# Performance work log

Hardware: AMD Instinct MI355X
Metric: run time of the kernel (lower is better)

The kernel has to match this reference:

```python
"""Hybrid bidirectional encoder trunk (2 layers) applied to two request batches with shared weights.

Inputs:  x_prompt (BATCH, SEQ, D_MODEL), x_sample (DEC_BATCH, DEC_SEQ, D_MODEL), plus weights.
Outputs: (y_prompt (BATCH, SEQ, D_MODEL), y_sample (DEC_BATCH, DEC_SEQ, D_MODEL)).

Even layers: one combined input projection -> [2-D neighbourhood attention heads | Fourier (2-D DFT) channel groups]
             -> concatenation -> one output projection, residual add.
Odd layers:  one combined input projection -> differential attention with T5 bucket bias -> per-head RMSNorm
             -> output projection, residual add.
Every layer: pre-RMSNorm SwiGLU FFN with residual add. Final RMSNorm.
"""
import math
import jax, jax.numpy as jnp
from jax import lax

D_MODEL = 4096
BATCH = 2
SEQ = 8192
DEPTH = 2
DEC_BATCH = 4
DEC_SEQ = 2048

HEAD_DIM = 128
GRID_W = 64
NA_HEADS = D_MODEL // 2 // HEAD_DIM
NA_WIDTH = NA_HEADS * HEAD_DIM
NA_ROWS = 8
NA_COLS = 16
FNET_GROUPS = 4
FNET_GROUP_DIM = D_MODEL // 2 // FNET_GROUPS
FNET_WIDTH = FNET_GROUPS * FNET_GROUP_DIM
EVEN_IN = 3 * NA_WIDTH + FNET_WIDTH
DIFF_HEADS = D_MODEL // (2 * HEAD_DIM)
DIFF_WIDTH = DIFF_HEADS * 2 * HEAD_DIM
ODD_IN = 3 * DIFF_WIDTH
Q_BLOCK = 128
T5_BUCKETS = 32
T5_MAX_DIST = 128
FFN_HIDDEN = ((8 * D_MODEL + 3 * 256 - 1) // (3 * 256)) * 256
N_EVEN = (DEPTH + 1) // 2
N_ODD = DEPTH // 2
RMS_EPS = 1e-6
SUBLN_EPS = 1e-5


def rmsnorm(x, g, eps=RMS_EPS):
    xf = x.astype(jnp.float32)
    y = xf * lax.rsqrt(jnp.mean(xf * xf, axis=-1, keepdims=True) + eps)
    return (y * g.astype(jnp.float32)).astype(x.dtype)


def lambda_init_fn(layer):
    return 0.8 - 0.6 * math.exp(-0.3 * layer)


def t5_bucket(rel):
    nb = T5_BUCKETS // 2
    max_exact = nb // 2
    ret = (rel > 0).astype(jnp.int32) * nb
    n = jnp.abs(rel)
    nf = jnp.maximum(n, 1).astype(jnp.float32)
    large = max_exact + (jnp.log(nf / max_exact) / math.log(T5_MAX_DIST / max_exact)
                         * (nb - max_exact)).astype(jnp.int32)
    large = jnp.minimum(large, nb - 1)
    return ret + jnp.where(n < max_exact, n, large)


def neighbourhood_attention(q, k, v, rpb):
    B, S, H, d = q.shape
    rows = S // GRID_W
    kh = min(NA_ROWS, rows)
    kw = NA_COLS
    qg = q.reshape(B, rows, GRID_W, H, d).transpose(1, 0, 2, 3, 4)
    kg = k.reshape(B, rows, GRID_W, H, d)
    vg = v.reshape(B, rows, GRID_W, H, d)
    row_ids = jnp.arange(rows, dtype=jnp.int32)
    row_start = jnp.clip(row_ids - kh // 2, 0, rows - kh)
    col_ids = jnp.arange(GRID_W, dtype=jnp.int32)
    col_start = jnp.clip(col_ids - kw // 2, 0, GRID_W - kw)
    col_idx = col_start[:, None] + jnp.arange(kw, dtype=jnp.int32)[None, :]
    col_bias_idx = col_idx - col_ids[:, None] + (NA_COLS - 1)
    scale = HEAD_DIM ** -0.5

    def row_block(args):
        q_row, r, rs = args
        k_rows = lax.dynamic_slice_in_dim(kg, rs, kh, axis=1)
        v_rows = lax.dynamic_slice_in_dim(vg, rs, kh, axis=1)
        k_win = k_rows[:, :, col_idx]
        v_win = v_rows[:, :, col_idx]
        s = jnp.einsum('bchd,bicjhd->bhcij', q_row, k_win,
                       preferred_element_type=jnp.float32) * scale
        dr = rs + jnp.arange(kh, dtype=jnp.int32) - r + (NA_ROWS - 1)
        bias = rpb[:, dr][:, :, col_bias_idx]
        s = s + jnp.transpose(bias, (0, 2, 1, 3)).astype(jnp.float32)[None]
        p = jax.nn.softmax(s.reshape(B, H, GRID_W, kh * kw), axis=-1)
        p = p.reshape(B, H, GRID_W, kh, kw).astype(v.dtype)
        return jnp.einsum('bhcij,bicjhe->bche', p, v_win)

    out = lax.map(row_block, (qg, row_ids, row_start))
    return out.transpose(1, 0, 2, 3, 4).reshape(B, S, H, d)


def fourier_mix(u):
    B, S, _ = u.shape
    ug = u.reshape(B, S, FNET_GROUPS, FNET_GROUP_DIM).astype(jnp.float32)
    f = jnp.fft.fft2(ug, axes=(1, 3), norm='ortho')
    return jnp.real(f).astype(u.dtype).reshape(B, S, FNET_WIDTH)


def differential_attention(q1, q2, k1, k2, v, t5_bias, lam):
    B, S, H, d = q1.shape
    nblk = S // Q_BLOCK
    qb1 = q1.reshape(B, nblk, Q_BLOCK, H, d).transpose(1, 0, 2, 3, 4)
    qb2 = q2.reshape(B, nblk, Q_BLOCK, H, d).transpose(1, 0, 2, 3, 4)
    starts = jnp.arange(nblk, dtype=jnp.int32) * Q_BLOCK
    kpos = jnp.arange(S, dtype=jnp.int32)
    scale = HEAD_DIM ** -0.5

    def block(args):
        qa, qb, start = args
        qpos = start + jnp.arange(Q_BLOCK, dtype=jnp.int32)
        bias = t5_bias[t5_bucket(kpos[None, :] - qpos[:, None])]
        bias = jnp.transpose(bias, (2, 0, 1)).astype(jnp.float32)[None]
        s1 = jnp.einsum('bqhd,bkhd->bhqk', qa, k1, preferred_element_type=jnp.float32) * scale + bias
        s2 = jnp.einsum('bqhd,bkhd->bhqk', qb, k2, preferred_element_type=jnp.float32) * scale + bias
        p = jax.nn.softmax(s1, axis=-1) - lam * jax.nn.softmax(s2, axis=-1)
        return jnp.einsum('bhqk,bkhe->bqhe', p.astype(v.dtype), v)

    out = lax.map(block, (qb1, qb2, starts))
    return out.transpose(1, 0, 2, 3, 4).reshape(B, S, H, 2 * d)


def trunk(x, norm_mix, norm_ffn, w_in_even, rpb_na, w_out_even, w_in_odd,
          lambda_q1, lambda_k1, lambda_q2, lambda_k2, subln_w, w_out_odd, t5_bias,
          w_gate, w_up, w_down, norm_final):
    B, S, _ = x.shape
    for layer in range(DEPTH):
        h = rmsnorm(x, norm_mix[layer])
        if layer % 2 == 0:
            e = layer // 2
            proj = h @ w_in_even[e]
            qa = proj[..., :NA_WIDTH].reshape(B, S, NA_HEADS, HEAD_DIM)
            ka = proj[..., NA_WIDTH:2 * NA_WIDTH].reshape(B, S, NA_HEADS, HEAD_DIM)
            va = proj[..., 2 * NA_WIDTH:3 * NA_WIDTH].reshape(B, S, NA_HEADS, HEAD_DIM)
            ub = proj[..., 3 * NA_WIDTH:]
            oa = neighbourhood_attention(qa, ka, va, rpb_na[e]).reshape(B, S, NA_WIDTH)
            ob = fourier_mix(ub)
            x = x + jnp.concatenate([oa, ob], axis=-1) @ w_out_even[e]
        else:
            o = layer // 2
            proj = h @ w_in_odd[o]
            q = proj[..., :DIFF_WIDTH].reshape(B, S, DIFF_HEADS, 2, HEAD_DIM)
            k = proj[..., DIFF_WIDTH:2 * DIFF_WIDTH].reshape(B, S, DIFF_HEADS, 2, HEAD_DIM)
            v = proj[..., 2 * DIFF_WIDTH:].reshape(B, S, DIFF_HEADS, 2 * HEAD_DIM)
            lam_init = lambda_init_fn(layer)
            lam = (jnp.exp(jnp.sum(lambda_q1[o].astype(jnp.float32) * lambda_k1[o].astype(jnp.float32)))
                   - jnp.exp(jnp.sum(lambda_q2[o].astype(jnp.float32) * lambda_k2[o].astype(jnp.float32)))
                   + lam_init)
            att = differential_attention(q[..., 0, :], q[..., 1, :], k[..., 0, :], k[..., 1, :],
                                         v, t5_bias, lam)
            att = rmsnorm(att, subln_w[o], eps=SUBLN_EPS) * (1.0 - lam_init)
            x = x + att.reshape(B, S, DIFF_WIDTH) @ w_out_odd[o]
        h = rmsnorm(x, norm_ffn[layer])
        x = x + (jax.nn.silu(h @ w_gate[layer]) * (h @ w_up[layer])) @ w_down[layer]
    return rmsnorm(x, norm_final)


def setup_inputs(seed: int = 0) -> dict:
    key = jax.random.key(seed)
    ks = jax.random.split(key, 20)
    f32 = jnp.float32

    def nrm(k, shape, scale):
        return jax.random.normal(k, shape, f32) * scale

    return {
        'x_prompt': nrm(ks[0], (BATCH, SEQ, D_MODEL), 1.0),
        'x_sample': nrm(ks[1], (DEC_BATCH, DEC_SEQ, D_MODEL), 1.0),
        'norm_mix': 1.0 + nrm(ks[2], (DEPTH, D_MODEL), 0.01),
        'norm_ffn': 1.0 + nrm(ks[3], (DEPTH, D_MODEL), 0.01),
        'w_in_even': nrm(ks[4], (N_EVEN, D_MODEL, EVEN_IN), D_MODEL ** -0.5),
        'rpb_na': nrm(ks[5], (N_EVEN, NA_HEADS, 2 * NA_ROWS - 1, 2 * NA_COLS - 1), 0.1),
        'w_out_even': nrm(ks[6], (N_EVEN, NA_WIDTH + FNET_WIDTH, D_MODEL), (NA_WIDTH + FNET_WIDTH) ** -0.5),
        'w_in_odd': nrm(ks[7], (N_ODD, D_MODEL, ODD_IN), D_MODEL ** -0.5),
        'lambda_q1': nrm(ks[8], (N_ODD, HEAD_DIM), 0.1),
        'lambda_k1': nrm(ks[9], (N_ODD, HEAD_DIM), 0.1),
        'lambda_q2': nrm(ks[10], (N_ODD, HEAD_DIM), 0.1),
        'lambda_k2': nrm(ks[11], (N_ODD, HEAD_DIM), 0.1),
        'subln_w': 1.0 + nrm(ks[12], (N_ODD, 2 * HEAD_DIM), 0.01),
        'w_out_odd': nrm(ks[13], (N_ODD, DIFF_WIDTH, D_MODEL), DIFF_WIDTH ** -0.5),
        't5_bias': nrm(ks[14], (T5_BUCKETS, DIFF_HEADS), 0.1),
        'w_gate': nrm(ks[15], (DEPTH, D_MODEL, FFN_HIDDEN), D_MODEL ** -0.5),
        'w_up': nrm(ks[16], (DEPTH, D_MODEL, FFN_HIDDEN), D_MODEL ** -0.5),
        'w_down': nrm(ks[17], (DEPTH, FFN_HIDDEN, D_MODEL), FFN_HIDDEN ** -0.5),
        'norm_final': 1.0 + nrm(ks[18], (D_MODEL,), 0.01),
    }


def reference(x_prompt, x_sample, norm_mix, norm_ffn, w_in_even, rpb_na, w_out_even, w_in_odd,
              lambda_q1, lambda_k1, lambda_q2, lambda_k2, subln_w, w_out_odd, t5_bias,
              w_gate, w_up, w_down, norm_final):
    y_prompt = trunk(x_prompt, norm_mix, norm_ffn, w_in_even, rpb_na, w_out_even, w_in_odd,
                     lambda_q1, lambda_k1, lambda_q2, lambda_k2, subln_w, w_out_odd, t5_bias,
                     w_gate, w_up, w_down, norm_final)
    y_sample = trunk(x_sample, norm_mix, norm_ffn, w_in_even, rpb_na, w_out_even, w_in_odd,
                     lambda_q1, lambda_k1, lambda_q2, lambda_k2, subln_w, w_out_odd, t5_bias,
                     w_gate, w_up, w_down, norm_final)
    return (y_prompt, y_sample)
```

## Files before the change

### kernel.hip

```cpp
#include <hip/hip_runtime.h>
#include <cstdio>
#include <cstdint>

#define GAS __attribute__((address_space(1)))
#define LAS __attribute__((address_space(3)))
typedef unsigned short bf16;
typedef short bf16x8 __attribute__((ext_vector_type(8)));
typedef short s16x4 __attribute__((ext_vector_type(4)));
typedef float f32x4 __attribute__((ext_vector_type(4)));
typedef float f32x16 __attribute__((ext_vector_type(16)));
typedef unsigned u32x4 __attribute__((ext_vector_type(4)));
typedef unsigned u32x2 __attribute__((ext_vector_type(2)));

constexpr int DM = 4096, NTOK = 24576, NTOK_P = 16384, FF = 11008;
constexpr int EVEN_IN = 8192, ODD_IN = 12288;
constexpr float RMS_EPS = 1e-6f, SUBLN_EPS = 1e-5f;
constexpr float LOG2E = 1.4426950408889634f;
constexpr float ATT_C = 0.088388347648318440f * LOG2E;
constexpr float LAM_INIT = 0.35550906759f;

constexpr size_t MiB = 1u << 20;
constexpr size_t WS_CTL = 0, CTL_ZERO_BYTES = 1 * MiB;
constexpr size_t WS_WIE = 2 * MiB, WS_WOE = 66 * MiB, WS_WIO = 98 * MiB, WS_WOO = 194 * MiB;
constexpr size_t WS_WGU0 = 226 * MiB, WS_WGU1 = 398 * MiB, WS_WD0 = 570 * MiB, WS_WD1 = 656 * MiB;
constexpr size_t WS_XB = 742 * MiB, WS_MIX = 934 * MiB, WS_PROJ = 1126 * MiB, WS_VT = WS_PROJ + 384 * MiB, WS_END = 1702 * MiB;
constexpr size_t DO_A8 = 0, DO_A2 = 256 * MiB, DO_FC = 272 * MiB;
constexpr int CW_BAR = 4096;
constexpr int CW_LAM = 64;
constexpr size_t CTL_SSQ = 65536;
static_assert(CTL_SSQ + 5 * (size_t)NTOK * 4 <= CTL_ZERO_BYTES, "ctl");

constexpr int RING_BYTES = 131072;
constexpr int EX_OFF = RING_BYTES, EX_MISC = EX_OFF, EX_WS = EX_OFF + 256, EX_TAB = EX_OFF + 2304;
constexpr int LDS_BYTES = 147456;

#define LDS_WAIT() asm volatile("s_waitcnt lgkmcnt(0)" ::: "memory")
#define VM_WAIT() asm volatile("s_waitcnt vmcnt(0)" ::: "memory")
#define SBAR() __builtin_amdgcn_sched_barrier(0)

__device__ __forceinline__ unsigned cvt_pk_bf16(float lo, float hi) { unsigned r; asm volatile("v_cvt_pk_bf16_f32 %0, %1, %2" : "=v"(r) : "v"(lo), "v"(hi)); return r; }

#define XB_TMO      128
#define XB_XCNT(j)  (256  + 64 * (j))
#define XB_XSUB(j)  (1280 + 64 * (j))
#define XB_XGEN(j)  (2304 + 64 * (j))
#define XB_TOP      3328
#define XB_TOPGEN   3392
#define XCD_BAR_WORDS 3456
#define XB_SPIN_CAP (1u << 20)
__device__ __forceinline__ unsigned xb_ld(unsigned* p)              { return __hip_atomic_load(p, __ATOMIC_RELAXED, __HIP_MEMORY_SCOPE_AGENT); }
__device__ __forceinline__ unsigned xb_add(unsigned* p, unsigned v) { return __hip_atomic_fetch_add(p, v, __ATOMIC_RELAXED, __HIP_MEMORY_SCOPE_AGENT); }
__device__ __forceinline__ unsigned xb_xcc_id() { return (unsigned)__builtin_amdgcn_s_getreg((3 << 11) | 20) & 0xFu; }
#define XB_SPIN(cond, bar) do { unsigned _sp = 0; while (cond) { __builtin_amdgcn_s_sleep(1); \
    if ((++_sp & 255u) == 0u) { if (xb_ld(&(bar)[XB_TMO])) break; if (_sp > XB_SPIN_CAP) { atomicAdd(&(bar)[XB_TMO], 1u); break; } } } } while (0)
struct XcdBarrier { unsigned* bar; unsigned x; volatile LAS unsigned* st; };
__device__ __forceinline__ XcdBarrier xcd_barrier_post(unsigned* bar, volatile LAS unsigned* st) {
    XcdBarrier b; b.bar = bar; b.x = xb_xcc_id(); b.st = st;
    if (threadIdx.x == 0) (void)xb_add(&bar[XB_XCNT(b.x)], 1u);
    return b;
}
__device__ __forceinline__ void xcd_barrier_complete(unsigned* bar, unsigned x, unsigned& nloc, unsigned& nx) {
    const unsigned G = gridDim.x * gridDim.y * gridDim.z;
    unsigned sum, cnt, mine, sp = 0u;
    for (;;) {
        sum = 0u; cnt = 0u; mine = 0u;
#pragma unroll
        for (unsigned j = 0; j < 16; ++j) { const unsigned c = xb_ld(&bar[XB_XCNT(j)]); sum += c; cnt += (c > 0u) ? 1u : 0u; mine = (j == x) ? c : mine; }
        if (sum == G) break;
        __builtin_amdgcn_s_sleep(1);
        if ((++sp & 255u) == 0u) { if (xb_ld(&bar[XB_TMO])) break; if (sp > XB_SPIN_CAP) { atomicAdd(&bar[XB_TMO], 1u); break; } }
    }
    nloc = mine > 0u ? mine : 1u; nx = cnt > 0u ? cnt : 1u;
}
__device__ __forceinline__ void xcd_barrier(const XcdBarrier& b) {
    asm volatile("s_waitcnt vmcnt(0)" ::: "memory");
    __syncthreads();
    if (threadIdx.x == 0) {
        unsigned* bar = b.bar;
        __builtin_amdgcn_s_waitcnt(0);
        unsigned nloc = b.st[0], nx = b.st[1];
        if (nloc == 0u) { xcd_barrier_complete(bar, b.x, nloc, nx); b.st[0] = nloc; b.st[1] = nx; }
        const unsigned old = xb_add(&bar[XB_XSUB(b.x)], 1u);
        const unsigned gen = old / nloc;
        if (old + 1u == (gen + 1u) * nloc) {
            __builtin_amdgcn_fence(__ATOMIC_RELEASE, "agent");
            asm volatile("s_waitcnt vmcnt(0)" ::: "memory");
            const unsigned og = xb_add(&bar[XB_TOP], 1u);
            const unsigned tg = og / nx;
            if (og + 1u == (tg + 1u) * nx) xb_add(&bar[XB_TOPGEN], 1u);
            else XB_SPIN(xb_ld(&bar[XB_TOPGEN]) == tg, bar);
            __builtin_amdgcn_fence(__ATOMIC_ACQUIRE, "agent");
            xb_add(&bar[XB_XGEN(b.x)], 1u);
            asm volatile("s_waitcnt vmcnt(0)" ::: "memory");
        } else {
            XB_SPIN(xb_ld(&bar[XB_XGEN(b.x)]) == gen, bar);
            __builtin_amdgcn_fence(__ATOMIC_ACQUIRE, "agent");
            asm volatile("s_waitcnt vmcnt(0)" ::: "memory");
        }
    }
    __syncthreads();
}

__device__ __forceinline__ int lane_id_opaque() { int l = (int)__builtin_amdgcn_mbcnt_hi(~0u, __builtin_amdgcn_mbcnt_lo(~0u, 0u)); asm volatile("" : "+v"(l)); return l & 63; }

namespace gm {
constexpr int BM = 256, BK = 64, HALF = 128, HTB = HALF * BK * 2, NXCD = 8, WGM = 8;
__host__ __device__ __forceinline__ int lds_byte(int r, int c) { const int st = (r >> 4) * 2 + (c >> 5), rr = r & 15, cc = c & 31, ob = rr * 64 + cc * 2; return st * 1024 + (ob ^ (((ob >> 9) & 1) << 5)); }
__host__ __device__ __forceinline__ void stage_rc(int b, int& R, int& C) { const int st = b / 1024, sb = b % 1024, swz = sb ^ (((sb >> 9) & 1) << 5); R = (st >> 1) * 16 + swz / 64; C = (st & 1) * 32 + (swz % 64) / 2; }
__host__ __device__ __forceinline__ int perm32(int rho) { const int n = rho >> 4, i = rho & 15; return 8 * (i >> 2) + 4 * n + (i & 3); }

struct Unit { const char* A; const char* B; char* C; int ldc; int row0; int col0; };

struct GridOrder {
    int nM, nN, nwg, G, c; const char* A; const char* B; char* C; size_t atile, btile; int ldc, esz;
    __device__ __forceinline__ void init(int M, int N, int G_, int c_, const void* A_, size_t lda_bytes, const void* B_, size_t ldb_bytes, void* C_, int ldc_, int esz_) {
        nM = M / BM; nN = N / BM; nwg = nM * nN; G = G_; c = c_; A = (const char*)A_; B = (const char*)B_; C = (char*)C_; atile = lda_bytes * BM; btile = ldb_bytes * BM; ldc = ldc_; esz = esz_; }
    __device__ __forceinline__ bool next(int i, Unit& u) const {
        const long L = (long)i * G + c; if (L >= nwg) return false;
        int wgid = (int)L; { const int q = nwg / NXCD, r = nwg % NXCD, xcd = wgid % NXCD, off = wgid / NXCD; wgid = (xcd < r ? xcd * (q + 1) : r * (q + 1) + (xcd - r) * q) + off; }
        const int nig = WGM * nN, gid = wgid / nig, fm = gid * WGM, gsz = (nM - fm) < WGM ? (nM - fm) : WGM;
        const int pm = fm + ((wgid % nig) % gsz), pn = (wgid % nig) / gsz;
        u.A = A + (size_t)pm * atile; u.B = B + (size_t)pn * btile; u.row0 = pm * BM; u.col0 = pn * BM; u.ldc = ldc;
        u.C = C + ((size_t)u.row0 * ldc + u.col0) * esz; return true;
    }
};

struct EpiBf16 {
    static constexpr bool PERM = true;
    const float* ssq; float scale;
    __device__ __forceinline__ void operator()(const f32x4 (&acc)[2][2][4][2], const Unit& u, int wr, int wc, int fr, int fq) const {
        bf16* base = (bf16*)u.C + wc * 32 + 8 * fq;
#pragma unroll
        for (int ai = 0; ai < 2; ++ai)
#pragma unroll
            for (int m = 0; m < 4; ++m) { const int r = ai * HALF + wr * 64 + m * 16 + fr;
                float s = scale; if (ssq) s *= __builtin_amdgcn_rsqf(ssq[u.row0 + r] * (1.0f / DM) + RMS_EPS);
                bf16* rowp = base + (size_t)r * u.ldc;
#pragma unroll
                for (int bj = 0; bj < 2; ++bj) { const f32x4 v0 = acc[ai][bj][m][0] * s, v1 = acc[ai][bj][m][1] * s;
                    u32x4 w; w.x = cvt_pk_bf16(v0[0], v0[1]); w.y = cvt_pk_bf16(v0[2], v0[3]); w.z = cvt_pk_bf16(v1[0], v1[1]); w.w = cvt_pk_bf16(v1[2], v1[3]);
                    *(u32x4*)(rowp + bj * HALF) = w; } }
    }
};
struct EpiSwiglu {
    static constexpr bool PERM = true;
    const float* ssq; bf16* H;
    __device__ __forceinline__ void operator()(const f32x4 (&acc)[2][2][4][2], const Unit& u, int wr, int wc, int fr, int fq) const {
        bf16* base = H + (size_t)u.row0 * FF + (u.col0 >> 1) + wc * 32 + 8 * fq;
#pragma unroll
        for (int ai = 0; ai < 2; ++ai)
#pragma unroll
            for (int m = 0; m < 4; ++m) { const int r = ai * HALF + wr * 64 + m * 16 + fr;
                const float s = __builtin_amdgcn_rsqf(ssq[u.row0 + r] * (1.0f / DM) + RMS_EPS);
                float hv[8];
#pragma unroll
                for (int n = 0; n < 2; ++n)
#pragma unroll
                    for (int j = 0; j < 4; ++j) { const float g = acc[ai][0][m][n][j] * s, up = acc[ai][1][m][n][j] * s;
                        const float e = __builtin_amdgcn_exp2f(-g * LOG2E); hv[n * 4 + j] = g * __builtin_amdgcn_rcpf(1.0f + e) * up; }
                u32x4 w; w.x = cvt_pk_bf16(hv[0], hv[1]); w.y = cvt_pk_bf16(hv[2], hv[3]); w.z = cvt_pk_bf16(hv[4], hv[5]); w.w = cvt_pk_bf16(hv[6], hv[7]);
                *(u32x4*)(base + (size_t)r * FF) = w; }
    }
};
struct EpiResid {
    static constexpr bool PERM = false;
    const float* xp; const float* xs; int from_input;
    float* X; bf16* XB; float* ssq; int write_xb;
    __device__ __forceinline__ void operator()(const f32x4 (&acc)[2][2][4][2], const Unit& u, int wr, int wc, int fr, int fq) const {
        const float* rbase = from_input ? (u.row0 < NTOK_P ? xp + (size_t)u.row0 * DM : xs + (size_t)(u.row0 - NTOK_P) * DM) : X + (size_t)u.row0 * DM;
        const int c0 = u.col0 + wc * 32 + 4 * fq;
#pragma unroll
        for (int ai = 0; ai < 2; ++ai)
#pragma unroll
            for (int m = 0; m < 4; ++m) { const int r = ai * HALF + wr * 64 + m * 16 + fr; const size_t off = (size_t)r * DM + c0;
                float s = 0.f;
#pragma unroll
                for (int bj = 0; bj < 2; ++bj)
#pragma unroll
                    for (int n = 0; n < 2; ++n) { const f32x4 rv = *(const f32x4*)(rbase + off + bj * HALF + n * 16); const f32x4 v = rv + acc[ai][bj][m][n];
                        *(f32x4*)(X + (size_t)u.row0 * DM + off + bj * HALF + n * 16) = v;
                        s += (v[0] * v[0] + v[1] * v[1]) + (v[2] * v[2] + v[3] * v[3]);
                        if (write_xb) { u32x2 w; w.x = cvt_pk_bf16(v[0], v[1]); w.y = cvt_pk_bf16(v[2], v[3]); *(u32x2*)(XB + (size_t)u.row0 * DM + off + bj * HALF + n * 16) = w; } }
                s += __shfl_xor(s, 16); s += __shfl_xor(s, 32);
                if (fq == 0) unsafeAtomicAdd(ssq + u.row0 + r, s);
                asm volatile("" ::: "memory"); }
    }
};

template <class Epi, class Sched>
__device__ __forceinline__ void gemm_phase(LAS unsigned char* lds, const int wave, const int K, const int lda, const int ldb, const Sched& S, const Epi& E) {
    const int lane = lane_id_opaque(), wid = wave, tid = wid * 64 + lane, wr = wid >> 2, wc = wid & 3, fr = lane & 15, fq = lane >> 4;
    const int nt = K / BK;
    unsigned voffA[2], voffB[2];
#pragma unroll
    for (int i = 0; i < 2; ++i) { int R, C; stage_rc(tid * 16 + i * 8192, R, C); const int Rb = Epi::PERM ? ((R & ~31) + perm32(R & 31)) : R;
        voffA[i] = (unsigned)(R * lda + C) * 2u; voffB[i] = (unsigned)(Rb * ldb + C) * 2u; }
    const size_t kstep = (size_t)(BK * 2);
    const size_t hstepA = (size_t)HALF * lda * 2, hstepB = (size_t)HALF * ldb * 2;
    const unsigned ldsw = (unsigned)wid * 1024u;
    const int aoff = lds_byte(wr * 64 + fr, fq * 8), boff = lds_byte(wc * 32 + fr, fq * 8);
#define PG8_SA(b, h) (((b) * 2 + (h)) * HTB)
#define PG8_SB(b, h) ((4 + (b) * 2 + (h)) * HTB)
#define PG8_STAGE(bufoff, gbase, voff) do { _Pragma("unroll") for (int _i = 0; _i < 2; ++_i) \
        __builtin_amdgcn_global_load_lds((const unsigned*)((const char*)(gbase) + (voff)[_i]), (LAS unsigned*)(lds + (bufoff) + ldsw + _i * 8192), 16, 0, 0); } while (0)
#define PG8_LDA(dst, b, h) do { _Pragma("unroll") for (int m = 0; m < 4; ++m) _Pragma("unroll") for (int k = 0; k < 2; ++k) dst[m][k] = *(const LAS bf16x8*)(lds + PG8_SA(b, h) + aoff + m * 2048 + k * 1024); } while (0)
#define PG8_LDB(dst, b, h) do { _Pragma("unroll") for (int n = 0; n < 2; ++n) _Pragma("unroll") for (int k = 0; k < 2; ++k) dst[n][k] = *(const LAS bf16x8*)(lds + PG8_SB(b, h) + boff + n * 2048 + k * 1024); } while (0)
#define PG8_MMA(ai, bj, At, Bt) do { __builtin_amdgcn_s_setprio(1); _Pragma("unroll") for (int m = 0; m < 4; ++m) _Pragma("unroll") for (int n = 0; n < 2; ++n) _Pragma("unroll") for (int k = 0; k < 2; ++k) \
        acc[ai][bj][m][n] = __builtin_amdgcn_mfma_f32_16x16x32_bf16(Bt[n][k], At[m][k], acc[ai][bj][m][n], 0, 0, 0); __builtin_amdgcn_s_setprio(0); } while (0)
#define PG8_WAIT_V(n) asm volatile("s_waitcnt vmcnt(" #n ")" ::: "memory")
#define PG8_WAIT_L(n) asm volatile("s_waitcnt lgkmcnt(" #n ")" ::: "memory")
#define PG8_BAR __builtin_amdgcn_s_barrier()
#define PG8_SCHED __builtin_amdgcn_sched_barrier(0)
    Unit cur, nxt; int ui = 0;
    if (!S.next(0, cur)) return;
    f32x4 acc[2][2][4][2];
#pragma unroll
    for (int a = 0; a < 2; ++a)
#pragma unroll
        for (int b = 0; b < 2; ++b)
#pragma unroll
            for (int m = 0; m < 4; ++m)
#pragma unroll
                for (int n = 0; n < 2; ++n) acc[a][b][m][n] = (f32x4){0.f, 0.f, 0.f, 0.f};
    bf16x8 At[4][2], B0[2][2], B1[2][2];
    const char* cA = cur.A; const char* cB = cur.B;
    PG8_STAGE(PG8_SB(0, 0), cB, voffB); PG8_STAGE(PG8_SB(0, 1), cB + hstepB, voffB); PG8_STAGE(PG8_SA(0, 0), cA, voffA); PG8_STAGE(PG8_SA(0, 1), cA + hstepA, voffA);
    if (wr == 1) PG8_BAR;
    PG8_WAIT_V(2); PG8_BAR;
    PG8_STAGE(PG8_SB(1, 0), cB + kstep, voffB); PG8_STAGE(PG8_SA(1, 0), cA + kstep, voffA); PG8_STAGE(PG8_SB(1, 1), cB + hstepB + kstep, voffB);
    PG8_WAIT_V(6); PG8_BAR;
    for (;;) {
        const bool has_next = S.next(ui + 1, nxt);
        const char* nA = has_next ? nxt.A : cA; const char* nB = has_next ? nxt.B : cB;
        for (int t = 0; t < nt; t += 2) {
            const bool last = (t == nt - 2);
            const char* a1 = cA + (size_t)(t + 1) * kstep;
            const char* a2 = last ? nA : cA + (size_t)(t + 2) * kstep; const char* b2 = last ? nB : cB + (size_t)(t + 2) * kstep;
            const char* a3 = a2 + kstep; const char* b3 = b2 + kstep;
            PG8_LDB(B0, 0, 0); PG8_LDB(B1, 0, 1); PG8_SCHED; PG8_LDA(At, 0, 0); PG8_STAGE(PG8_SA(1, 1), a1 + hstepA, voffA);
            PG8_WAIT_V(8); PG8_WAIT_L(0); PG8_BAR; PG8_MMA(0, 0, At, B0); PG8_MMA(0, 1, At, B1); PG8_BAR; PG8_SCHED;
            PG8_LDA(At, 0, 1); PG8_STAGE(PG8_SB(0, 0), b2, voffB); PG8_STAGE(PG8_SB(0, 1), b2 + hstepB, voffB); PG8_STAGE(PG8_SA(0, 0), a2, voffA);
            PG8_WAIT_V(8); PG8_WAIT_L(0); PG8_BAR; PG8_MMA(1, 0, At, B0); PG8_MMA(1, 1, At, B1); PG8_BAR; PG8_SCHED;
            PG8_LDB(B0, 1, 0); PG8_LDB(B1, 1, 1); PG8_SCHED; PG8_LDA(At, 1, 0); PG8_STAGE(PG8_SA(0, 1), a2 + hstepA, voffA);
            PG8_WAIT_V(8); PG8_WAIT_L(0); PG8_BAR; PG8_MMA(0, 0, At, B0); PG8_MMA(0, 1, At, B1); PG8_BAR; PG8_SCHED;
            PG8_LDA(At, 1, 1); PG8_STAGE(PG8_SB(1, 0), b3, voffB); PG8_STAGE(PG8_SB(1, 1), b3 + hstepB, voffB); PG8_STAGE(PG8_SA(1, 0), a3, voffA);
            PG8_WAIT_V(8); PG8_WAIT_L(0); PG8_BAR; PG8_MMA(1, 0, At, B0); PG8_MMA(1, 1, At, B1); PG8_BAR; PG8_SCHED;
        }
        if (wr == 0) PG8_BAR;
        E(acc, cur, wr, wc, fr, fq);
        if (!has_next) break;
#pragma unroll
        for (int a = 0; a < 2; ++a)
#pragma unroll
            for (int b = 0; b < 2; ++b)
#pragma unroll
                for (int m = 0; m < 4; ++m)
#pragma unroll
                    for (int n = 0; n < 2; ++n) acc[a][b][m][n] = (f32x4){0.f, 0.f, 0.f, 0.f};
        cur = nxt; cA = nA; cB = nB; ++ui;
        if (wr == 1) PG8_BAR;
    }
    PG8_WAIT_V(0);
    PG8_BAR;
#undef PG8_SA
#undef PG8_SB
#undef PG8_STAGE
#undef PG8_LDA
#undef PG8_LDB
#undef PG8_MMA
#undef PG8_WAIT_V
#undef PG8_WAIT_L
#undef PG8_BAR
#undef PG8_SCHED
}
}

struct Frame {
    LAS unsigned char* lds;
    int wave, vcu, G;
};
struct SeqInfo { int row0, S; };
__device__ __forceinline__ SeqInfo seq_info(int q) { SeqInfo s; if (q < 2) { s.row0 = q * 8192; s.S = 8192; } else { s.row0 = NTOK_P + (q - 2) * 2048; s.S = 2048; } return s; }

__device__ __forceinline__ float wave_sum(float v) {
#pragma unroll
    for (int o = 1; o < 64; o <<= 1) v += __shfl_xor(v, o);
    return v;
}

__device__ __forceinline__ void p0_item(const float* W, int K, int N, const float* g, bf16* WT, int k0, int n0, int drow0, LAS float* scr, int lane) {
    const int n4 = (lane & 7) * 4;
#pragma unroll
    for (int i = 0; i < 8; ++i) { const int kk = (lane >> 3) + 8 * i;
        f32x4 v = *(const f32x4*)(W + (size_t)(k0 + kk) * N + n0 + n4);
        if (g) v = v * g[k0 + kk];
        scr[kk * 33 + n4 + 0] = v[0]; scr[kk * 33 + n4 + 1] = v[1]; scr[kk * 33 + n4 + 2] = v[2]; scr[kk * 33 + n4 + 3] = v[3]; }
    LDS_WAIT(); asm volatile("" ::: "memory");
    const int c = lane & 7;
#pragma unroll
    for (int j = 0; j < 4; ++j) { const int n = (lane >> 3) + 8 * j; const LAS float* s = scr + (8 * c) * 33 + n;
        u32x4 o; o.x = cvt_pk_bf16(s[0 * 33], s[1 * 33]); o.y = cvt_pk_bf16(s[2 * 33], s[3 * 33]); o.z = cvt_pk_bf16(s[4 * 33], s[5 * 33]); o.w = cvt_pk_bf16(s[6 * 33], s[7 * 33]);
        *(u32x4*)(WT + (size_t)(drow0 + n) * K + k0 + 8 * c) = o; }
    LDS_WAIT(); asm volatile("" ::: "memory");
}
struct WJob { const float* W; const float* g; bf16* WT; int K, N, mode; };

#define KSWZ(row, colB) ((row) * 256 + ((colB) ^ (((row) & 7) << 4)))
__device__ __forceinline__ int crow(int r, int hi) { return (r & 3) + 8 * (r >> 2) + 4 * hi; }
__device__ __forceinline__ int swap23(int k) { return (k & ~0xC) | ((k & 4) << 1) | ((k & 8) >> 1); }
__device__ __forceinline__ int v_rd_base(int lane) { return ((lane & 3) << 3) | (((lane >> 2) & 3) << 6) | (((lane >> 4) & 1) << 5) | (((lane >> 5) & 1) << 8); }
template <int OFF> __device__ __forceinline__ s16x4 tr_read(unsigned vb) {
    s16x4 r; asm volatile("ds_read_b64_tr_b16 %0, %1 offset:%2" : "=&v"(r) : "v"(vb), "i"(OFF) : "memory"); return r;
}
__device__ __forceinline__ void qkt(f32x16& p0, f32x16& p1, const LAS unsigned char* Ks, const bf16x8 (&qr)[8], int r32, int hi) {
    p0 = (f32x16){0.f, 0.f, 0.f, 0.f, 0.f, 0.f, 0.f, 0.f, 0.f, 0.f, 0.f, 0.f, 0.f, 0.f, 0.f, 0.f}; p1 = p0;
    const LAS unsigned char* k0p = Ks + r32 * 256; const LAS unsigned char* k1p = Ks + (32 + r32) * 256; const int sw = (r32 & 7) << 4;
    bf16x8 a0 = *(const LAS bf16x8*)(k0p + ((hi * 16) ^ sw)), a1 = *(const LAS bf16x8*)(k1p + ((hi * 16) ^ sw));
#pragma unroll
    for (int d0 = 0; d0 < 8; ++d0) {
        bf16x8 n0 = a0, n1 = a1;
        if (d0 < 7) { const int cb = ((d0 + 1) * 32 + hi * 16) ^ sw; n0 = *(const LAS bf16x8*)(k0p + cb); n1 = *(const LAS bf16x8*)(k1p + cb); }
        p0 = __builtin_amdgcn_mfma_f32_32x32x16_bf16(a0, qr[d0], p0, 0, 0, 0);
        p1 = __builtin_amdgcn_mfma_f32_32x32x16_bf16(a1, qr[d0], p1, 0, 0, 0);
        a0 = n0; a1 = n1;
        SBAR();
    }
}
template <int D0, int NCB> __device__ __forceinline__ void pv_one(f32x16& od, unsigned vb, bf16x8 pa0, bf16x8 pa1, bf16x8 pa2, bf16x8 pa3) {
#define VRO(ks, half) (D0 * 512 + (ks) * (NCB * 1024) + (half) * (NCB * 512))
    const s16x4 l0 = tr_read<VRO(0, 0)>(vb), h0 = tr_read<VRO(0, 1)>(vb), l1 = tr_read<VRO(1, 0)>(vb), h1 = tr_read<VRO(1, 1)>(vb);
    const s16x4 l2 = tr_read<VRO(2, 0)>(vb), h2 = tr_read<VRO(2, 1)>(vb), l3 = tr_read<VRO(3, 0)>(vb), h3 = tr_read<VRO(3, 1)>(vb);
#undef VRO
    asm volatile("s_waitcnt lgkmcnt(0)" ::: "memory"); SBAR();
#define PK(L, H) (bf16x8){L[0], L[1], L[2], L[3], H[0], H[1], H[2], H[3]}
    od = __builtin_amdgcn_mfma_f32_32x32x16_bf16(pa0, PK(l0, h0), od, 0, 0, 0);
    od = __builtin_amdgcn_mfma_f32_32x32x16_bf16(pa1, PK(l1, h1), od, 0, 0, 0);
    od = __builtin_amdgcn_mfma_f32_32x32x16_bf16(pa2, PK(l2, h2), od, 0, 0, 0);
    od = __builtin_amdgcn_mfma_f32_32x32x16_bf16(pa3, PK(l3, h3), od, 0, 0, 0);
#undef PK
}
__device__ __forceinline__ void softmax_tile(f32x16& p0, f32x16& p1, float& m_reg, float& l_reg, float& alpha, bf16x8& pa0, bf16x8& pa1, bf16x8& pa2, bf16x8& pa3) {
    float pmax = p0[0];
#pragma unroll
    for (int r = 1; r < 16; ++r) pmax = fmaxf(pmax, p0[r]);
#pragma unroll
    for (int r = 0; r < 16; ++r) pmax = fmaxf(pmax, p1[r]);
    { auto rr = __builtin_amdgcn_permlane32_swap(__float_as_uint(pmax), __float_as_uint(pmax), false, false);
      pmax = fmaxf(__uint_as_float(rr[0]), __uint_as_float(rr[1])); }
    const float mn = fmaxf(m_reg, pmax);
    alpha = __builtin_amdgcn_exp2f(m_reg - mn); m_reg = mn;
#pragma unroll
    for (int r = 0; r < 16; ++r) p0[r] = __builtin_amdgcn_exp2f(p0[r] - mn);
#pragma unroll
    for (int r = 0; r < 16; ++r) p1[r] = __builtin_amdgcn_exp2f(p1[r] - mn);
    float ps = 0.f;
#pragma unroll
    for (int r = 0; r < 16; ++r) ps += p0[r];
#pragma unroll
    for (int r = 0; r < 16; ++r) ps += p1[r];
    { auto rr = __builtin_amdgcn_permlane32_swap(__float_as_uint(ps), __float_as_uint(ps), false, false);
      ps = __uint_as_float(rr[0]) + __uint_as_float(rr[1]); }
    l_reg = l_reg * alpha + ps;
#define PK4(P, BASE, OUT) do { unsigned a0 = cvt_pk_bf16(P[BASE + 0], P[BASE + 1]), a1 = cvt_pk_bf16(P[BASE + 2], P[BASE + 3]);   \
    unsigned b0 = cvt_pk_bf16(P[BASE + 4], P[BASE + 5]), b1 = cvt_pk_bf16(P[BASE + 6], P[BASE + 7]);                              \
    auto r0 = __builtin_amdgcn_permlane32_swap(a0, b0, false, false); auto r1 = __builtin_amdgcn_permlane32_swap(a1, b1, false, false); \
    u32x4 w = {r0[0], r1[0], r0[1], r1[1]}; OUT = *reinterpret_cast<bf16x8*>(&w); } while (0)
    PK4(p0, 0, pa0); PK4(p0, 8, pa1); PK4(p1, 0, pa2); PK4(p1, 8, pa3);
#undef PK4
}
__device__ __forceinline__ void k_src(int b, int& row, int& col) { row = b >> 8; const int cb = (b & 255) ^ ((row & 7) << 4); col = cb >> 1; }
template <int NCB> __device__ __forceinline__ void v_src(int b, int& key, int& col) {
    const int st = b >> 9, e = (b & 511) >> 1; const int kk = (st / NCB) * 8 + (e >> 5); key = swap23(kk); col = (st % NCB) * 32 + (e & 31);
}
__device__ __forceinline__ void glds16(const void* g, LAS unsigned char* l) { __builtin_amdgcn_global_load_lds((const unsigned*)g, (LAS unsigned*)l, 16, 0, 0); }

__device__ __forceinline__ const void* karg_ptr(int off) {
    asm volatile("" : "+s"(off));
    const __attribute__((address_space(4))) char* ka = (const __attribute__((address_space(4))) char*)__builtin_amdgcn_kernarg_segment_ptr();
    return *(const void* const __attribute__((address_space(4)))*)(ka + off);
}
#define KIN(i) ((const float*)karg_ptr(8 * (i)))
#define KOUT() ((float*)karg_ptr(152))
#define KWS() ((unsigned char*)karg_ptr(160))

struct Args { const float* in[19]; float* out; unsigned char* ws; };

__global__ void __launch_bounds__(512, 2) mega_fwd(Args args) {
    extern __shared__ __attribute__((aligned(16))) unsigned char lds_raw[];
    Frame F; F.lds = (LAS unsigned char*)lds_raw;
    F.wave = __builtin_amdgcn_readfirstlane(threadIdx.x >> 6);
    F.G = gridDim.x; { const int bx = blockIdx.x; F.vcu = (F.G % 8 == 0) ? (bx % 8) * (F.G / 8) + bx / 8 : bx; }
    volatile LAS unsigned* MISC = (volatile LAS unsigned*)(F.lds + EX_MISC);
    if (threadIdx.x < 64) MISC[threadIdx.x] = 0u;
    __syncthreads();
    (void)xcd_barrier_post((unsigned*)KWS() + CW_BAR, MISC + 8);
#ifndef PH_MASK
#define PH_MASK 0x1FFF
#endif
#define IN(k) ((PH_MASK >> (k)) & 1)
#define SEAM(k) do { if (IN(k) && IN((k) + 1)) { XcdBarrier b_; b_.bar = (unsigned*)KWS() + CW_BAR; b_.x = xb_xcc_id(); b_.st = MISC + 8; xcd_barrier(b_); } } while (0)
#define P_XPROMPT KIN(0)
#define P_XSAMPLE KIN(1)
#define P_SSQ ((float*)(KWS() + WS_CTL + CTL_SSQ))
#define P_X KOUT()
#define P_WS(off) ((bf16*)(KWS() + (off)))

    if (IN(0)) {
        const float* x_prompt = KIN(0); const float* x_sample = KIN(1); const float* norm_mix = KIN(2); const float* norm_ffn = KIN(3);
        const float* w_in_even = KIN(4); const float* w_out_even = KIN(6); const float* w_in_odd = KIN(7); const float* w_out_odd = KIN(13);
        const float* w_gate = KIN(15); const float* w_up = KIN(16); const float* w_down = KIN(17);
        unsigned char* ws = KWS(); float* ssq = (float*)(ws + WS_CTL + CTL_SSQ); unsigned* ctl = (unsigned*)ws;
        bf16* WIE = (bf16*)(ws + WS_WIE); bf16* WOE = (bf16*)(ws + WS_WOE); bf16* WIO = (bf16*)(ws + WS_WIO); bf16* WOO = (bf16*)(ws + WS_WOO);
        bf16* WGU0 = (bf16*)(ws + WS_WGU0); bf16* WGU1 = (bf16*)(ws + WS_WGU1); bf16* WD0 = (bf16*)(ws + WS_WD0); bf16* WD1 = (bf16*)(ws + WS_WD1);
        bf16* XB = (bf16*)(ws + WS_XB);
        unsigned char* outb = (unsigned char*)KOUT(); bf16* A8 = (bf16*)(outb + DO_A8); bf16* A2 = (bf16*)(outb + DO_A2); bf16* FC = (bf16*)(outb + DO_FC);
        const int p0lane = lane_id_opaque(), p0tid = F.wave * 64 + p0lane;
        LAS float* scr = (LAS float*)(F.lds + F.wave * 16384);
        const int gw = F.vcu * 8 + F.wave, NGW = F.G * 8;
        const size_t WFF = (size_t)DM * FF;
        {
            constexpr int I0 = 64 * 256, I1 = 64 * 128, I2 = 64 * 384, I3 = 64 * 128, IG = 64 * 344, ID = 172 * 128;
            constexpr int NITEMS = I0 + I1 + I2 + I3 + 4 * IG + 2 * ID;
            for (int it = gw; it < NITEMS; it += NGW) {
                int r = it; WJob j;
                if (r < I0) j = WJob{w_in_even, norm_mix, WIE, DM, EVEN_IN, 0};
                else if ((r -= I0) < I1) j = WJob{w_out_even, nullptr, WOE, DM, DM, 0};
                else if ((r -= I1) < I2) j = WJob{w_in_odd, norm_mix + DM, WIO, DM, ODD_IN, 0};
                else if ((r -= I2) < I3) j = WJob{w_out_odd, nullptr, WOO, DM, DM, 0};
                else if ((r -= I3) < IG) j = WJob{w_gate, norm_ffn, WGU0, DM, FF, 1};
                else if ((r -= IG) < IG) j = WJob{w_up, norm_ffn, WGU0, DM, FF, 2};
                else if ((r -= IG) < IG) j = WJob{w_gate + WFF, norm_ffn + DM, WGU1, DM, FF, 1};
                else if ((r -= IG) < IG) j = WJob{w_up + WFF, norm_ffn + DM, WGU1, DM, FF, 2};
                else if ((r -= IG) < ID) j = WJob{w_down, nullptr, WD0, FF, DM, 0};
                else { r -= ID; j = WJob{w_down + WFF, nullptr, WD1, FF, DM, 0}; }
                const int nblk = j.N / 32, kb = r / nblk, nb = r % nblk, n0 = nb * 32;
                const int drow0 = j.mode == 0 ? n0 : (256 * (n0 >> 7) + (n0 & 127) + (j.mode == 2 ? 128 : 0));
                p0_item(j.W, j.K, j.N, j.g, j.WT, kb * 64, n0, drow0, scr, p0lane);
            }
        }
        for (int m = gw; m < NTOK; m += NGW) {
            const float* xr = (m < NTOK_P ? x_prompt + (size_t)m * DM : x_sample + (size_t)(m - NTOK_P) * DM);
            float s = 0.f;
#pragma unroll 4
            for (int j = 0; j < 16; ++j) { const f32x4 v = *(const f32x4*)(xr + j * 256 + p0lane * 4);
                s += (v[0] * v[0] + v[1] * v[1]) + (v[2] * v[2] + v[3] * v[3]);
                u32x2 w; w.x = cvt_pk_bf16(v[0], v[1]); w.y = cvt_pk_bf16(v[2], v[3]); *(u32x2*)(XB + (size_t)m * DM + j * 256 + p0lane * 4) = w; }
            s = wave_sum(s);
            if (p0lane == 0) ssq[m] = s;
        }
        {
            const long gt = (long)F.vcu * 512 + p0tid, NGT = (long)F.G * 512;
            constexpr long C8 = 8192L * 16384 / 8, C2 = 2048L * 4096 / 8, CF = 1024L * 512 / 8;
            for (long ch = gt; ch < C8 + C2 + CF; ch += NGT) {
                bf16* dst; int k, j0, S, mode;
                if (ch < C8) { k = (int)(ch / 2048); j0 = (int)(ch % 2048) * 8; S = 8192; dst = A8 + (size_t)k * 16384 + j0; mode = 0; }
                else if (ch < C8 + C2) { const long c = ch - C8; k = (int)(c / 512); j0 = (int)(c % 512) * 8; S = 2048; dst = A2 + (size_t)k * 4096 + j0; mode = 0; }
                else { const long c = ch - C8 - C2; k = (int)(c / 64); j0 = (int)(c % 64) * 8; S = 512; dst = FC + (size_t)k * 512 + j0; mode = 1; }
                float v[8];
#pragma unroll
                for (int e = 0; e < 8; ++e) { int j = j0 + e; bool sn; int kk = k;
                    if (mode == 0) { sn = j >= S; if (sn) j -= S; } else { sn = k >= 512; if (sn) kk = k - 512; }
                    const int r = (kk * j) & (S - 1); const float fr = (float)r / (float)S;
                    v[e] = sn ? (mode == 0 ? -__builtin_amdgcn_sinf(fr) : __builtin_amdgcn_sinf(fr)) : __builtin_amdgcn_cosf(fr); }
                u32x4 w; w.x = cvt_pk_bf16(v[0], v[1]); w.y = cvt_pk_bf16(v[2], v[3]); w.z = cvt_pk_bf16(v[4], v[5]); w.w = cvt_pk_bf16(v[6], v[7]);
                *(u32x4*)dst = w;
            }
        }
        if (blockIdx.x == 0 && F.wave == 0) {
            float a = 0.f, b = 0.f;
            const float* lambda_q1 = KIN(8); const float* lambda_k1 = KIN(9); const float* lambda_q2 = KIN(10); const float* lambda_k2 = KIN(11);
            for (int i = p0lane; i < 128; i += 64) { a += lambda_q1[i] * lambda_k1[i]; b += lambda_q2[i] * lambda_k2[i]; }
            a = wave_sum(a); b = wave_sum(b);
            if (p0lane == 0) ((float*)ctl)[CW_LAM] = __expf(a) - __expf(b) + LAM_INIT;
        }
    }
    SEAM(0);

    if (IN(1)) {
        unsigned char* ws = KWS(); float* ssq = (float*)(ws + WS_CTL + CTL_SSQ); bf16* XB = (bf16*)(ws + WS_XB); bf16* WIE = (bf16*)(ws + WS_WIE); bf16* PROJ = (bf16*)(ws + WS_PROJ);
        gm::GridOrder S; S.init(NTOK, EVEN_IN, F.G, (int)blockIdx.x, XB, (size_t)DM * 2, WIE, (size_t)DM * 2, PROJ, EVEN_IN, 2);
        gm::EpiBf16 E{ssq, 1.0f};
        gm::gemm_phase(F.lds, F.wave, DM, DM, DM, S, E);
    }
    SEAM(1);

    if (IN(2)) {
        unsigned char* ws = KWS(); bf16* PROJ = (bf16*)(ws + WS_PROJ); bf16* VT = (bf16*)(ws + WS_VT); bf16* MIX = (bf16*)(ws + WS_MIX);
        bf16* FC = (bf16*)((unsigned char*)KOUT() + DO_FC); const float* rpb_na = KIN(5);
        {
            struct Sch { int G, c; const bf16* FC; const bf16* PROJ; bf16* VT;
                __device__ __forceinline__ bool next(int i, gm::Unit& u) const {
                    const int L = i * G + c; if (L >= 1536) return false;
                    int q, g, pm, pn;
                    if (L < 1024) { q = L >> 9; const int r = L & 511; g = r >> 7; pm = (r >> 5) & 3; pn = r & 31; }
                    else { const int l2 = L - 1024; q = 2 + (l2 >> 7); const int r = l2 & 127; g = r >> 5; pm = (r >> 3) & 3; pn = r & 7; }
                    const SeqInfo si = seq_info(q);
                    u.A = (const char*)(FC + (size_t)pm * 256 * 512);
                    u.B = (const char*)(PROJ + (size_t)(si.row0 + pn * 256) * EVEN_IN + 6144 + g * 512);
                    u.ldc = 2 * si.S; u.row0 = 0; u.col0 = 0;
                    u.C = (char*)(VT + (size_t)4096 * si.row0 + (size_t)(g * 512 + (pm & 1) * 256) * (2 * si.S) + (size_t)(pm >> 1) * si.S + pn * 256);
                    return true; } };
            Sch S{F.G, (int)blockIdx.x, FC, PROJ, VT};
            gm::EpiBf16 E{nullptr, 1.0f};
            gm::gemm_phase(F.lds, F.wave, 512, 512, EVEN_IN, S, E);
        }
        {
            const int w = F.wave, lane = lane_id_opaque(), tid = w * 64 + lane, r32 = lane & 31, hi = lane >> 5, hh = w >> 1, c0 = 32 * (w & 1);
            LAS float* tab = (LAS float*)(F.lds + EX_TAB);
            LAS float* wsl = (LAS float*)(F.lds + EX_WS) + w * 64;
            const LAS unsigned char* Kl = F.lds + hh * 16384; const unsigned vb = (unsigned)(uintptr_t)(F.lds + 65536 + hh * 16384) + v_rd_base(lane);
            const int upw = 1536 / F.G;
            for (int U = F.vcu * upw; U < (F.vcu + 1) * upw && U < 1536; ++U) {
                int q, hq, r;
                if (U < 1024) { q = U >> 9; const int t = U & 511; hq = t >> 7; r = t & 127; } else { const int t2 = U - 1024; q = 2 + (t2 >> 7); const int t = t2 & 127; hq = t >> 5; r = t & 31; }
                const SeqInfo si = seq_info(q); const int rows = si.S >> 6;
                int rs = r - 4; rs = rs < 0 ? 0 : (rs > rows - 8 ? rows - 8 : rs);
                const int h = 4 * hq + hh;
                __syncthreads();
                for (int e = tid; e < 4 * 8 * 32; e += 512) { const int dc = e & 31, i = (e >> 5) & 7, hd = e >> 8; const int dr = rs + i - r + 7;
                    tab[e] = dc < 31 ? rpb_na[((size_t)(4 * hq + hd) * 15 + dr) * 31 + dc] * LOG2E : 0.f; }
                bf16x8 qr[8];
                { const bf16* Qw = PROJ + (size_t)(si.row0 + r * 64 + c0 + r32) * EVEN_IN + h * 128 + hi * 8;
#pragma unroll
                  for (int d0 = 0; d0 < 8; ++d0) qr[d0] = *(const bf16x8*)(Qw + d0 * 16); }
                float m_reg = -1e30f, l_reg = 0.f; f32x16 o[4];
#pragma unroll
                for (int d = 0; d < 4; ++d) o[d] = (f32x16){0.f, 0.f, 0.f, 0.f, 0.f, 0.f, 0.f, 0.f, 0.f, 0.f, 0.f, 0.f, 0.f, 0.f, 0.f, 0.f};
                const int c = c0 + r32; int cs = c - 8; cs = cs < 0 ? 0 : (cs > 48 ? 48 : cs);
                for (int i = 0; i < 8; ++i) {
                    __syncthreads();
                    {
                        const bf16* src = PROJ + (size_t)(si.row0 + (rs + i) * 64) * EVEN_IN + (w < 4 ? 2048 + (4 * hq + w) * 128 : 4096 + (4 * hq + w - 4) * 128);
                        LAS unsigned char* dst = F.lds + w * 16384;
#pragma unroll 4
                        for (int j = 0; j < 16; ++j) { const int b = j * 1024 + lane * 16; int row, col;
                            if (w < 4) k_src(b, row, col); else v_src<4>(b, row, col);
                            glds16(src + (size_t)row * EVEN_IN + col, dst + j * 1024); }
                    }
                    VM_WAIT(); __syncthreads();
                    f32x16 p0, p1; qkt(p0, p1, Kl, qr, r32, hi);
                    const LAS float* tb = tab + (hh * 8 + i) * 32;
#pragma unroll
                    for (int rr = 0; rr < 16; ++rr) {
                        { const int kc = crow(rr, hi); const bool ok = (unsigned)(kc - cs) < 16u; const int dc = kc - c + 15; const float bv = tb[ok ? dc : 0];
                          p0[rr] = ok ? fmaf(p0[rr], ATT_C, bv) : -1e30f; }
                        { const int kc = 32 + crow(rr, hi); const bool ok = (unsigned)(kc - cs) < 16u; const int dc = kc - c + 15; const float bv = tb[ok ? dc : 0];
                          p1[rr] = ok ? fmaf(p1[rr], ATT_C, bv) : -1e30f; }
                    }
                    float alpha; bf16x8 pa0, pa1, pa2, pa3;
                    softmax_tile(p0, p1, m_reg, l_reg, alpha, pa0, pa1, pa2, pa3);
                    if (hi == 0) wsl[r32] = alpha; LDS_WAIT();
#pragma unroll
                    for (int d = 0; d < 4; ++d)
#pragma unroll
                        for (int rr = 0; rr < 16; ++rr) o[d][rr] *= wsl[crow(rr, hi)];
                    pv_one<0, 4>(o[0], vb, pa0, pa1, pa2, pa3); pv_one<1, 4>(o[1], vb, pa0, pa1, pa2, pa3); pv_one<2, 4>(o[2], vb, pa0, pa1, pa2, pa3); pv_one<3, 4>(o[3], vb, pa0, pa1, pa2, pa3);
                }
                if (hi == 0) wsl[32 + r32] = l_reg; LDS_WAIT();
                bf16* Ow = MIX + (size_t)(si.row0 + r * 64 + c0) * DM + h * 128 + r32;
#pragma unroll
                for (int rr = 0; rr < 16; ++rr) { const int orow = crow(rr, hi); const float rl = __builtin_amdgcn_rcpf(wsl[32 + orow]);
#pragma unroll
                    for (int d = 0; d < 4; ++d) Ow[(size_t)orow * DM + d * 32] = (bf16)(cvt_pk_bf16(o[d][rr] * rl, 0.f) & 0xffffu); }
            }
            __syncthreads();
        }
    }
    SEAM(2);

    if (IN(3)) {
        unsigned char* ws = KWS(); bf16* VT = (bf16*)(ws + WS_VT); bf16* MIX = (bf16*)(ws + WS_MIX);
        unsigned char* outb = (unsigned char*)KOUT(); bf16* A8 = (bf16*)(outb + DO_A8); bf16* A2 = (bf16*)(outb + DO_A2);
        {
            struct Sch { int G, c; const bf16* A8; const bf16* VT; bf16* MIX;
                __device__ __forceinline__ bool next(int i, gm::Unit& u) const {
                    if (i >= 2 || G != 256) { if (G == 256) return false; const int L = i * G + c; if (L >= 512) return false; const int q = L >> 8, pm = (L >> 3) & 31, pn = L & 7; return fill(u, q, pm, pn); }
                    const int xcd = c & 7, j = c >> 3; return fill(u, i, 4 * xcd + (j >> 3), j & 7); }
                __device__ __forceinline__ bool fill(gm::Unit& u, int q, int pm, int pn) const {
                    u.A = (const char*)(A8 + (size_t)pm * 256 * 16384); u.B = (const char*)(VT + (size_t)4096 * (q * 8192) + (size_t)pn * 256 * 16384);
                    u.ldc = DM; u.row0 = 0; u.col0 = 0; u.C = (char*)(MIX + (size_t)(q * 8192 + pm * 256) * DM + 2048 + pn * 256); return true; } };
            Sch S{F.G, (int)blockIdx.x, A8, VT, MIX};
            gm::EpiBf16 E{nullptr, 1.0f / 2048.0f};
            gm::gemm_phase(F.lds, F.wave, 16384, 16384, 16384, S, E);
        }
        {
            struct Sch { int G, c; const bf16* A2; const bf16* VT; bf16* MIX;
                __device__ __forceinline__ bool next(int i, gm::Unit& u) const {
                    int q, pm, pn;
                    if (G == 256) { if (i >= 1) return false; const int xcd = c & 7, j = c >> 3; q = xcd >> 1; pm = 4 * (xcd & 1) + (j >> 3); pn = j & 7; }
                    else { const int L = i * G + c; if (L >= 256) return false; q = L >> 6; pm = (L >> 3) & 7; pn = L & 7; }
                    const int row0 = NTOK_P + q * 2048;
                    u.A = (const char*)(A2 + (size_t)pm * 256 * 4096); u.B = (const char*)(VT + (size_t)4096 * row0 + (size_t)pn * 256 * 4096);
                    u.ldc = DM; u.row0 = 0; u.col0 = 0; u.C = (char*)(MIX + (size_t)(row0 + pm * 256) * DM + 2048 + pn * 256); return true; } };
            Sch S{F.G, (int)blockIdx.x, A2, VT, MIX};
            gm::EpiBf16 E{nullptr, 1.0f / 1024.0f};
            gm::gemm_phase(F.lds, F.wave, 4096, 4096, 4096, S, E);
        }
    }
    SEAM(3);

    if (IN(4)) {
        unsigned char* ws = KWS(); float* ssq = (float*)(ws + WS_CTL + CTL_SSQ); bf16* XB = (bf16*)(ws + WS_XB); bf16* MIX = (bf16*)(ws + WS_MIX); bf16* HMID = (bf16*)(ws + WS_PROJ); bf16* PROJ = HMID;
        float* X = KOUT(); const float* x_prompt = KIN(0); const float* x_sample = KIN(1);
        bf16* WOE = (bf16*)(ws + WS_WOE); bf16* WIO = (bf16*)(ws + WS_WIO); bf16* WOO = (bf16*)(ws + WS_WOO);
        bf16* WGU0 = (bf16*)(ws + WS_WGU0); bf16* WGU1 = (bf16*)(ws + WS_WGU1); bf16* WD0 = (bf16*)(ws + WS_WD0); bf16* WD1 = (bf16*)(ws + WS_WD1);
        (void)ssq; (void)XB; (void)MIX; (void)HMID; (void)PROJ; (void)X; (void)x_prompt; (void)x_sample; (void)WOE; (void)WIO; (void)WOO; (void)WGU0; (void)WGU1; (void)WD0; (void)WD1;
        gm::GridOrder S; S.init(NTOK, DM, F.G, (int)blockIdx.x, MIX, (size_t)DM * 2, WOE, (size_t)DM * 2, X, DM, 4);
        gm::EpiResid E{x_prompt, x_sample, 1, X, XB, ssq + NTOK, 1};
        gm::gemm_phase(F.lds, F.wave, DM, DM, DM, S, E);
    }
    SEAM(4);
    if (IN(5)) {
        unsigned char* ws = KWS(); float* ssq = (float*)(ws + WS_CTL + CTL_SSQ); bf16* XB = (bf16*)(ws + WS_XB); bf16* MIX = (bf16*)(ws + WS_MIX); bf16* HMID = (bf16*)(ws + WS_PROJ); bf16* PROJ = HMID;
        float* X = KOUT(); const float* x_prompt = KIN(0); const float* x_sample = KIN(1);
        bf16* WOE = (bf16*)(ws + WS_WOE); bf16* WIO = (bf16*)(ws + WS_WIO); bf16* WOO = (bf16*)(ws + WS_WOO);
        bf16* WGU0 = (bf16*)(ws + WS_WGU0); bf16* WGU1 = (bf16*)(ws + WS_WGU1); bf16* WD0 = (bf16*)(ws + WS_WD0); bf16* WD1 = (bf16*)(ws + WS_WD1);
        (void)ssq; (void)XB; (void)MIX; (void)HMID; (void)PROJ; (void)X; (void)x_prompt; (void)x_sample; (void)WOE; (void)WIO; (void)WOO; (void)WGU0; (void)WGU1; (void)WD0; (void)WD1;
        gm::GridOrder S; S.init(NTOK, 2 * FF, F.G, (int)blockIdx.x, XB, (size_t)DM * 2, WGU0, (size_t)DM * 2, HMID, FF, 2);
        gm::EpiSwiglu E{ssq + NTOK, HMID};
        gm::gemm_phase(F.lds, F.wave, DM, DM, DM, S, E);
    }
    SEAM(5);
    if (IN(6)) {
        unsigned char* ws = KWS(); float* ssq = (float*)(ws + WS_CTL + CTL_SSQ); bf16* XB = (bf16*)(ws + WS_XB); bf16* MIX = (bf16*)(ws + WS_MIX); bf16* HMID = (bf16*)(ws + WS_PROJ); bf16* PROJ = HMID;
        float* X = KOUT(); const float* x_prompt = KIN(0); const float* x_sample = KIN(1);
        bf16* WOE = (bf16*)(ws + WS_WOE); bf16* WIO = (bf16*)(ws + WS_WIO); bf16* WOO = (bf16*)(ws + WS_WOO);
        bf16* WGU0 = (bf16*)(ws + WS_WGU0); bf16* WGU1 = (bf16*)(ws + WS_WGU1); bf16* WD0 = (bf16*)(ws + WS_WD0); bf16* WD1 = (bf16*)(ws + WS_WD1);
        (void)ssq; (void)XB; (void)MIX; (void)HMID; (void)PROJ; (void)X; (void)x_prompt; (void)x_sample; (void)WOE; (void)WIO; (void)WOO; (void)WGU0; (void)WGU1; (void)WD0; (void)WD1;
        gm::GridOrder S; S.init(NTOK, DM, F.G, (int)blockIdx.x, HMID, (size_t)FF * 2, WD0, (size_t)FF * 2, X, DM, 4);
        gm::EpiResid E{x_prompt, x_sample, 0, X, XB, ssq + 2 * NTOK, 1};
        gm::gemm_phase(F.lds, F.wave, FF, FF, FF, S, E);
    }
    SEAM(6);
    if (IN(7)) {
        unsigned char* ws = KWS(); float* ssq = (float*)(ws + WS_CTL + CTL_SSQ); bf16* XB = (bf16*)(ws + WS_XB); bf16* MIX = (bf16*)(ws + WS_MIX); bf16* HMID = (bf16*)(ws + WS_PROJ); bf16* PROJ = HMID;
        float* X = KOUT(); const float* x_prompt = KIN(0); const float* x_sample = KIN(1);
        bf16* WOE = (bf16*)(ws + WS_WOE); bf16* WIO = (bf16*)(ws + WS_WIO); bf16* WOO = (bf16*)(ws + WS_WOO);
        bf16* WGU0 = (bf16*)(ws + WS_WGU0); bf16* WGU1 = (bf16*)(ws + WS_WGU1); bf16* WD0 = (bf16*)(ws + WS_WD0); bf16* WD1 = (bf16*)(ws + WS_WD1);
        (void)ssq; (void)XB; (void)MIX; (void)HMID; (void)PROJ; (void)X; (void)x_prompt; (void)x_sample; (void)WOE; (void)WIO; (void)WOO; (void)WGU0; (void)WGU1; (void)WD0; (void)WD1;
        gm::GridOrder S; S.init(NTOK, ODD_IN, F.G, (int)blockIdx.x, XB, (size_t)DM * 2, WIO, (size_t)DM * 2, PROJ, ODD_IN, 2);
        gm::EpiBf16 E{ssq + 2 * NTOK, 1.0f};
        gm::gemm_phase(F.lds, F.wave, DM, DM, DM, S, E);
    }
    SEAM(7);

    if (IN(8)) {
        unsigned char* ws = KWS(); bf16* PROJ = (bf16*)(ws + WS_PROJ); bf16* MIX = (bf16*)(ws + WS_MIX); const unsigned* ctl = (const unsigned*)ws;
        const float* subln_w = KIN(12); const float* t5_bias = KIN(14);
        const int w = F.wave, lane = lane_id_opaque(), tid = w * 64 + lane, r32 = lane & 31, hi = lane >> 5, mp = w >> 2, wq = w & 3;
        LAS float* tab = (LAS float*)(F.lds + EX_TAB);
        LAS float* wsl = (LAS float*)(F.lds + EX_WS) + w * 64;
        const float lam = ((const float*)ctl)[CW_LAM];
        const int NU = 3072;
        for (int uix = 0; ; ++uix) {
            int U;
            if (F.G == 256) { if (uix >= 12) break; U = uix < 8 ? F.vcu * 8 + uix : 2048 + F.vcu * 4 + (uix - 8); }
            else { U = uix * F.G + F.vcu; if (U >= NU) break; }
            int q, h, qb;
            if (U < 2048) { q = U >> 10; const int t = U & 1023; h = t >> 6; qb = t & 63; } else { const int t2 = U - 2048; q = 2 + (t2 >> 8); const int t = t2 & 255; h = t >> 4; qb = t & 15; }
            const SeqInfo si = seq_info(q); const int NT = si.S >> 6;
            __syncthreads();
            for (int e = tid; e < 257; e += 512) { const int rel = e - 128; const int n = rel < 0 ? -rel : rel; int bk = rel > 0 ? 16 : 0;
                if (n < 8) bk += n; else { int lg = 2 + (31 - __builtin_clz((unsigned)(n * n))); bk += lg > 15 ? 15 : lg; }
                tab[e] = t5_bias[bk * 16 + h] * LOG2E; }
            const int qpos0 = 128 * qb + 32 * wq;
            bf16x8 qr[8];
            { const bf16* Qw = PROJ + (size_t)(si.row0 + qpos0 + r32) * ODD_IN + h * 256 + mp * 128 + hi * 8;
#pragma unroll
              for (int d0 = 0; d0 < 8; ++d0) qr[d0] = *(const bf16x8*)(Qw + d0 * 16); }
            float m_reg = -1e30f, l_reg = 0.f; f32x16 o[8];
#pragma unroll
            for (int d = 0; d < 8; ++d) o[d] = (f32x16){0.f, 0.f, 0.f, 0.f, 0.f, 0.f, 0.f, 0.f, 0.f, 0.f, 0.f, 0.f, 0.f, 0.f, 0.f, 0.f};
            const bf16* kvbase = PROJ + (size_t)si.row0 * ODD_IN + h * 256;
#define DA_DMA(tile, bsel) do { const bf16* tb_ = kvbase + (size_t)((tile) * 64) * ODD_IN; LAS unsigned char* dst_ = F.lds + (bsel) * 65536 + w * 8192; \
            int ln_ = lane; asm volatile("" : "+v"(ln_));     \
            _Pragma("unroll") for (int j_ = 0; j_ < 8; ++j_) { const int pc_ = w * 8 + j_; int row_, col_; \
                if (pc_ < 32) { k_src((pc_ & 15) * 1024 + ln_ * 16, row_, col_); col_ += 4096 + (pc_ >> 4) * 128; } else { v_src<8>((pc_ - 32) * 1024 + ln_ * 16, row_, col_); col_ += 8192; } \
                glds16(tb_ + (unsigned)(row_ * ODD_IN + col_), dst_ + j_ * 1024); } } while (0)
            DA_DMA(0, 0); VM_WAIT(); __syncthreads();
            for (int j = 0; j < NT; ++j) {
                const int bsel = j & 1;
                if (j + 1 < NT) DA_DMA(j + 1, bsel ^ 1);
                const LAS unsigned char* Kl = F.lds + bsel * 65536 + mp * 16384;
                const unsigned vb = (unsigned)(uintptr_t)(F.lds + bsel * 65536 + 32768) + v_rd_base(lane);
                f32x16 p0, p1; qkt(p0, p1, Kl, qr, r32, hi);
                const int relb = 64 * j - (qpos0 + r32) + 128 + 4 * hi;
                SBAR();
#pragma unroll
                for (int g4 = 0; g4 < 4; ++g4) {
#pragma unroll
                    for (int r4 = 0; r4 < 4; ++r4) { const int rr = g4 * 4 + r4;
                        { int ix = relb + (rr & 3) + 8 * (rr >> 2); ix = ix < 0 ? 0 : (ix > 256 ? 256 : ix); p0[rr] = fmaf(p0[rr], ATT_C, tab[ix]); }
                        { int ix = relb + 32 + (rr & 3) + 8 * (rr >> 2); ix = ix < 0 ? 0 : (ix > 256 ? 256 : ix); p1[rr] = fmaf(p1[rr], ATT_C, tab[ix]); } }
                    SBAR();
                }
                float alpha; bf16x8 pa0, pa1, pa2, pa3;
                softmax_tile(p0, p1, m_reg, l_reg, alpha, pa0, pa1, pa2, pa3);
                SBAR();
                if (__any(alpha < 1.f)) {
                    if (hi == 0) wsl[r32] = alpha; LDS_WAIT();
#pragma unroll
                    for (int g4 = 0; g4 < 4; ++g4) {
#pragma unroll
                        for (int r4 = 0; r4 < 4; ++r4) { const int rr = g4 * 4 + r4; const float a = wsl[crow(rr, hi)];
#pragma unroll
                            for (int d = 0; d < 8; ++d) o[d][rr] *= a; }
                        SBAR();
                    }
                }
                SBAR();
                pv_one<0, 8>(o[0], vb, pa0, pa1, pa2, pa3); pv_one<1, 8>(o[1], vb, pa0, pa1, pa2, pa3); pv_one<2, 8>(o[2], vb, pa0, pa1, pa2, pa3); pv_one<3, 8>(o[3], vb, pa0, pa1, pa2, pa3);
                pv_one<4, 8>(o[4], vb, pa0, pa1, pa2, pa3); pv_one<5, 8>(o[5], vb, pa0, pa1, pa2, pa3); pv_one<6, 8>(o[6], vb, pa0, pa1, pa2, pa3); pv_one<7, 8>(o[7], vb, pa0, pa1, pa2, pa3);
                VM_WAIT(); __syncthreads();
            }
#undef DA_DMA
            if (hi == 0) wsl[32 + r32] = l_reg; LDS_WAIT();
            LAS float* xch = (LAS float*)(F.lds + wq * 32768);
            const float lsc = mp ? lam : 1.0f;
#pragma unroll
            for (int rr = 0; rr < 16; ++rr) { const float rl = __builtin_amdgcn_rcpf(wsl[32 + crow(rr, hi)]) * lsc;
#pragma unroll
                for (int d = 0; d < 8; ++d) o[d][rr] *= rl;
                if ((rr & 3) == 3) SBAR(); }
            if (mp == 1) {
#pragma unroll
                for (int d = 0; d < 8; ++d) {
#pragma unroll
                    for (int rr = 0; rr < 16; ++rr) xch[(d * 16 + rr) * 64 + lane] = o[d][rr];
                    SBAR(); }
            }
            __syncthreads();
            if (mp == 0) {
#pragma unroll
                for (int d = 0; d < 8; ++d) {
#pragma unroll
                    for (int rr = 0; rr < 16; ++rr) o[d][rr] -= xch[(d * 16 + rr) * 64 + lane];
                    SBAR(); }
                bf16* Ow = MIX + (size_t)(si.row0 + qpos0) * DM + h * 256 + r32;
                float gw_[8];
#pragma unroll
                for (int d = 0; d < 8; ++d) gw_[d] = subln_w[d * 32 + r32] * (1.0f - LAM_INIT);
#pragma unroll
                for (int rr = 0; rr < 16; ++rr) { float s = 0.f;
#pragma unroll
                    for (int d = 0; d < 8; ++d) s += o[d][rr] * o[d][rr];
                    s += __shfl_xor(s, 1); s += __shfl_xor(s, 2); s += __shfl_xor(s, 4); s += __shfl_xor(s, 8); s += __shfl_xor(s, 16);
                    const float rs_ = __builtin_amdgcn_rsqf(s * (1.0f / 256.0f) + SUBLN_EPS);
#pragma unroll
                    for (int d = 0; d < 8; ++d) Ow[(size_t)crow(rr, hi) * DM + d * 32] = (bf16)(cvt_pk_bf16(o[d][rr] * rs_ * gw_[d], 0.f) & 0xffffu);
                    if ((rr & 3) == 3) SBAR(); }
            }
        }
        __syncthreads();
    }
    SEAM(8);

    if (IN(9)) {
        unsigned char* ws = KWS(); float* ssq = (float*)(ws + WS_CTL + CTL_SSQ); bf16* XB = (bf16*)(ws + WS_XB); bf16* MIX = (bf16*)(ws + WS_MIX); bf16* HMID = (bf16*)(ws + WS_PROJ); bf16* PROJ = HMID;
        float* X = KOUT(); const float* x_prompt = KIN(0); const float* x_sample = KIN(1);
        bf16* WOE = (bf16*)(ws + WS_WOE); bf16* WIO = (bf16*)(ws + WS_WIO); bf16* WOO = (bf16*)(ws + WS_WOO);
        bf16* WGU0 = (bf16*)(ws + WS_WGU0); bf16* WGU1 = (bf16*)(ws + WS_WGU1); bf16* WD0 = (bf16*)(ws + WS_WD0); bf16* WD1 = (bf16*)(ws + WS_WD1);
        (void)ssq; (void)XB; (void)MIX; (void)HMID; (void)PROJ; (void)X; (void)x_prompt; (void)x_sample; (void)WOE; (void)WIO; (void)WOO; (void)WGU0; (void)WGU1; (void)WD0; (void)WD1;
        gm::GridOrder S; S.init(NTOK, DM, F.G, (int)blockIdx.x, MIX, (size_t)DM * 2, WOO, (size_t)DM * 2, X, DM, 4);
        gm::EpiResid E{x_prompt, x_sample, 0, X, XB, ssq + 3 * NTOK, 1};
        gm::gemm_phase(F.lds, F.wave, DM, DM, DM, S, E);
    }
    SEAM(9);
    if (IN(10)) {
        unsigned char* ws = KWS(); float* ssq = (float*)(ws + WS_CTL + CTL_SSQ); bf16* XB = (bf16*)(ws + WS_XB); bf16* MIX = (bf16*)(ws + WS_MIX); bf16* HMID = (bf16*)(ws + WS_PROJ); bf16* PROJ = HMID;
        float* X = KOUT(); const float* x_prompt = KIN(0); const float* x_sample = KIN(1);
        bf16* WOE = (bf16*)(ws + WS_WOE); bf16* WIO = (bf16*)(ws + WS_WIO); bf16* WOO = (bf16*)(ws + WS_WOO);
        bf16* WGU0 = (bf16*)(ws + WS_WGU0); bf16* WGU1 = (bf16*)(ws + WS_WGU1); bf16* WD0 = (bf16*)(ws + WS_WD0); bf16* WD1 = (bf16*)(ws + WS_WD1);
        (void)ssq; (void)XB; (void)MIX; (void)HMID; (void)PROJ; (void)X; (void)x_prompt; (void)x_sample; (void)WOE; (void)WIO; (void)WOO; (void)WGU0; (void)WGU1; (void)WD0; (void)WD1;
        gm::GridOrder S; S.init(NTOK, 2 * FF, F.G, (int)blockIdx.x, XB, (size_t)DM * 2, WGU1, (size_t)DM * 2, HMID, FF, 2);
        gm::EpiSwiglu E{ssq + 3 * NTOK, HMID};
        gm::gemm_phase(F.lds, F.wave, DM, DM, DM, S, E);
    }
    SEAM(10);
    if (IN(11)) {
        unsigned char* ws = KWS(); float* ssq = (float*)(ws + WS_CTL + CTL_SSQ); bf16* XB = (bf16*)(ws + WS_XB); bf16* MIX = (bf16*)(ws + WS_MIX); bf16* HMID = (bf16*)(ws + WS_PROJ); bf16* PROJ = HMID;
        float* X = KOUT(); const float* x_prompt = KIN(0); const float* x_sample = KIN(1);
        bf16* WOE = (bf16*)(ws + WS_WOE); bf16* WIO = (bf16*)(ws + WS_WIO); bf16* WOO = (bf16*)(ws + WS_WOO);
        bf16* WGU0 = (bf16*)(ws + WS_WGU0); bf16* WGU1 = (bf16*)(ws + WS_WGU1); bf16* WD0 = (bf16*)(ws + WS_WD0); bf16* WD1 = (bf16*)(ws + WS_WD1);
        (void)ssq; (void)XB; (void)MIX; (void)HMID; (void)PROJ; (void)X; (void)x_prompt; (void)x_sample; (void)WOE; (void)WIO; (void)WOO; (void)WGU0; (void)WGU1; (void)WD0; (void)WD1;
        gm::GridOrder S; S.init(NTOK, DM, F.G, (int)blockIdx.x, HMID, (size_t)FF * 2, WD1, (size_t)FF * 2, X, DM, 4);
        gm::EpiResid E{x_prompt, x_sample, 0, X, XB, ssq + 4 * NTOK, 0};
        gm::gemm_phase(F.lds, F.wave, FF, FF, FF, S, E);
    }
    SEAM(11);
    if (IN(12)) {
        float* X = KOUT(); const float* norm_final = KIN(18); float* ssq = (float*)(KWS() + WS_CTL + CTL_SSQ);
        const int gw = F.vcu * 8 + F.wave, NGW = F.G * 8, fl = lane_id_opaque();
        for (int m = gw; m < NTOK; m += NGW) {
            const float rs = __builtin_amdgcn_rsqf(ssq[4 * NTOK + m] * (1.0f / DM) + RMS_EPS);
            float* xr = X + (size_t)m * DM;
#pragma unroll 4
            for (int j = 0; j < 16; ++j) { const int cidx = j * 256 + fl * 4; const f32x4 v = *(const f32x4*)(xr + cidx); const f32x4 g = *(const f32x4*)(norm_final + cidx);
                *(f32x4*)(xr + cidx) = v * rs * g; }
        }
    }
#undef IN
#undef SEAM
}

extern "C" void kernel_launch(void* const* d_in, const int* in_sizes, int n_in, void* d_out, int out_size, void* d_ws, size_t ws_size, hipStream_t stream) {
    static int grid = 0;
    if (grid == 0) {
        if (n_in != 19 || out_size != NTOK * DM || ws_size < WS_END) { fprintf(stderr, "kernel_launch: unexpected shapes: n_in %d out %d ws %zu (need %zu)\n", n_in, out_size, ws_size, (size_t)WS_END); grid = -1; return; }
        int dev = 0, cus = 0, per_cu = 0;
        if (hipGetDevice(&dev) != hipSuccess || hipDeviceGetAttribute(&cus, hipDeviceAttributeMultiprocessorCount, dev) != hipSuccess) { grid = -1; return; }
        if (hipFuncSetAttribute((const void*)mega_fwd, hipFuncAttributeMaxDynamicSharedMemorySize, LDS_BYTES) != hipSuccess) { fprintf(stderr, "kernel_launch: hipFuncSetAttribute failed\n"); grid = -1; return; }
        if (hipOccupancyMaxActiveBlocksPerMultiprocessor(&per_cu, (const void*)mega_fwd, 512, LDS_BYTES) != hipSuccess || per_cu < 1)
            fprintf(stderr, "kernel_launch: occupancy query reports %d\n", per_cu);
        (void)hipGetLastError();
        grid = cus;
    }
    if (grid < 0) return;
    (void)hipMemsetAsync((char*)d_ws + WS_CTL, 0, CTL_ZERO_BYTES, stream);
    Args a{};
    for (int i = 0; i < 19; ++i) a.in[i] = (const float*)d_in[i];
    a.out = (float*)d_out; a.ws = (unsigned char*)d_ws;
    hipLaunchKernelGGL(mega_fwd, dim3(grid), dim3(512), LDS_BYTES, stream, a);
    const hipError_t le = hipPeekAtLastError();
    if (le != hipSuccess) fprintf(stderr, "kernel_launch: launch failed: %s\n", hipGetErrorName(le));
}
```

Baseline: 21.94 ms.

## Pad activation/weight row strides, split attention halves, defer softmax rescale, batch epilogue loads

Pads bf16 weight and activation rows to a stride of DM+128 so GEMM tiles avoid channel/bank conflicts. Restructures differential attention into per-half QK/PV pipelines with a far-field T5 bias path and lazy max updates that skip rescaling when the max grows by under a threshold. Stages attention output in LDS for coalesced stores, prefetches residual rows in the residual epilogue, and hoists rstd loads. It also adds a REP_PHASE debug repetition macro. The larger workspace and the thresholded lazy rescale carry some overflow and correctness risk.

```diff
diff --git a/kernel.hip b/kernel.hip
--- a/kernel.hip
+++ b/kernel.hip
@@ -13,6 +13,7 @@
 typedef unsigned u32x2 __attribute__((ext_vector_type(2)));
 
 constexpr int DM = 4096, NTOK = 24576, NTOK_P = 16384, FF = 11008;
+constexpr int LDX = DM + 128;
 constexpr int EVEN_IN = 8192, ODD_IN = 12288;
 constexpr float RMS_EPS = 1e-6f, SUBLN_EPS = 1e-5f;
 constexpr float LOG2E = 1.4426950408889634f;
@@ -21,9 +22,11 @@
 
 constexpr size_t MiB = 1u << 20;
 constexpr size_t WS_CTL = 0, CTL_ZERO_BYTES = 1 * MiB;
-constexpr size_t WS_WIE = 2 * MiB, WS_WOE = 66 * MiB, WS_WIO = 98 * MiB, WS_WOO = 194 * MiB;
-constexpr size_t WS_WGU0 = 226 * MiB, WS_WGU1 = 398 * MiB, WS_WD0 = 570 * MiB, WS_WD1 = 656 * MiB;
-constexpr size_t WS_XB = 742 * MiB, WS_MIX = 934 * MiB, WS_PROJ = 1126 * MiB, WS_VT = WS_PROJ + 384 * MiB, WS_END = 1702 * MiB;
+constexpr size_t WROW = (size_t)LDX * 2;
+constexpr size_t WS_WIE = 2 * MiB, WS_WOE = WS_WIE + 8192 * WROW, WS_WIO = WS_WOE + 4096 * WROW, WS_WOO = WS_WIO + 12288 * WROW;
+constexpr size_t WS_WGU0 = WS_WOO + 4096 * WROW, WS_WGU1 = WS_WGU0 + 22016 * WROW, WS_WD0 = WS_WGU1 + 22016 * WROW, WS_WD1 = WS_WD0 + 86 * MiB;
+constexpr size_t WS_XB = WS_WD1 + 86 * MiB, WS_MIX = WS_XB + (size_t)NTOK * WROW, WS_PROJ = WS_MIX + (size_t)NTOK * WROW, WS_VT = WS_PROJ + 384 * MiB, WS_END = WS_PROJ + 576 * MiB;
+static_assert(WS_END <= (size_t)1864 * MiB && WS_WGU0 % 256 == 0 && WS_XB % 256 == 0 && WS_PROJ % 256 == 0, "workspace map");
 constexpr size_t DO_A8 = 0, DO_A2 = 256 * MiB, DO_FC = 272 * MiB;
 constexpr int CW_BAR = 4096;
 constexpr int CW_LAM = 64;
@@ -125,16 +128,28 @@
     }
 };
 
+__device__ __forceinline__ void load_rstd8(float (&rs)[8], const float* ssq, int row0, int wr, int fr, float scale) {
+    if (ssq) {
+#pragma unroll
+        for (int g = 0; g < 8; ++g) rs[g] = ssq[row0 + (g >> 2) * HALF + wr * 64 + (g & 3) * 16 + fr];
+#pragma unroll
+        for (int g = 0; g < 8; ++g) rs[g] = __builtin_amdgcn_rsqf(rs[g] * (1.0f / DM) + RMS_EPS) * scale;
+    } else {
+#pragma unroll
+        for (int g = 0; g < 8; ++g) rs[g] = scale;
+    }
+}
 struct EpiBf16 {
     static constexpr bool PERM = true;
     const float* ssq; float scale;
     __device__ __forceinline__ void operator()(const f32x4 (&acc)[2][2][4][2], const Unit& u, int wr, int wc, int fr, int fq) const {
         bf16* base = (bf16*)u.C + wc * 32 + 8 * fq;
+        float rs[8]; load_rstd8(rs, ssq, u.row0, wr, fr, scale);
 #pragma unroll
         for (int ai = 0; ai < 2; ++ai)
 #pragma unroll
-            for (int m = 0; m < 4; ++m) { const int r = ai * HALF + wr * 64 + m * 16 + fr;
-                float s = scale; if (ssq) s *= __builtin_amdgcn_rsqf(ssq[u.row0 + r] * (1.0f / DM) + RMS_EPS);
+            for (int m = 0; m < 4; ++m) { int r = ai * HALF + wr * 64 + m * 16 + fr; asm volatile("" : "+v"(r));
+                const float s = rs[ai * 4 + m];
                 bf16* rowp = base + (size_t)r * u.ldc;
 #pragma unroll
                 for (int bj = 0; bj < 2; ++bj) { const f32x4 v0 = acc[ai][bj][m][0] * s, v1 = acc[ai][bj][m][1] * s;
@@ -147,11 +162,12 @@
     const float* ssq; bf16* H;
     __device__ __forceinline__ void operator()(const f32x4 (&acc)[2][2][4][2], const Unit& u, int wr, int wc, int fr, int fq) const {
         bf16* base = H + (size_t)u.row0 * FF + (u.col0 >> 1) + wc * 32 + 8 * fq;
+        float rs[8]; load_rstd8(rs, ssq, u.row0, wr, fr, 1.0f);
 #pragma unroll
         for (int ai = 0; ai < 2; ++ai)
 #pragma unroll
-            for (int m = 0; m < 4; ++m) { const int r = ai * HALF + wr * 64 + m * 16 + fr;
-                const float s = __builtin_amdgcn_rsqf(ssq[u.row0 + r] * (1.0f / DM) + RMS_EPS);
+            for (int m = 0; m < 4; ++m) { int r = ai * HALF + wr * 64 + m * 16 + fr; asm volatile("" : "+v"(r));
+                const float s = rs[ai * 4 + m];
                 float hv[8];
 #pragma unroll
                 for (int n = 0; n < 2; ++n)
@@ -169,21 +185,30 @@
     __device__ __forceinline__ void operator()(const f32x4 (&acc)[2][2][4][2], const Unit& u, int wr, int wc, int fr, int fq) const {
         const float* rbase = from_input ? (u.row0 < NTOK_P ? xp + (size_t)u.row0 * DM : xs + (size_t)(u.row0 - NTOK_P) * DM) : X + (size_t)u.row0 * DM;
         const int c0 = u.col0 + wc * 32 + 4 * fq;
-#pragma unroll
-        for (int ai = 0; ai < 2; ++ai)
-#pragma unroll
-            for (int m = 0; m < 4; ++m) { const int r = ai * HALF + wr * 64 + m * 16 + fr; const size_t off = (size_t)r * DM + c0;
-                float s = 0.f;
-#pragma unroll
-                for (int bj = 0; bj < 2; ++bj)
-#pragma unroll
-                    for (int n = 0; n < 2; ++n) { const f32x4 rv = *(const f32x4*)(rbase + off + bj * HALF + n * 16); const f32x4 v = rv + acc[ai][bj][m][n];
-                        *(f32x4*)(X + (size_t)u.row0 * DM + off + bj * HALF + n * 16) = v;
-                        s += (v[0] * v[0] + v[1] * v[1]) + (v[2] * v[2] + v[3] * v[3]);
-                        if (write_xb) { u32x2 w; w.x = cvt_pk_bf16(v[0], v[1]); w.y = cvt_pk_bf16(v[2], v[3]); *(u32x2*)(XB + (size_t)u.row0 * DM + off + bj * HALF + n * 16) = w; } }
-                s += __shfl_xor(s, 16); s += __shfl_xor(s, 32);
-                if (fq == 0) unsafeAtomicAdd(ssq + u.row0 + r, s);
-                asm volatile("" ::: "memory"); }
+        f32x4 rv[4], rn[4];
+        { int r = wr * 64 + fr; asm volatile("" : "+v"(r)); const unsigned off = (unsigned)r * DM + c0;
+#pragma unroll
+          for (int q = 0; q < 4; ++q) rv[q] = *(const f32x4*)(rbase + off + (q >> 1) * HALF + (q & 1) * 16); }
+#pragma unroll
+        for (int g = 0; g < 8; ++g) { const int ai = g >> 2, m = g & 3;
+            if (g < 7) { int r2 = ((g + 1) >> 2) * HALF + wr * 64 + ((g + 1) & 3) * 16 + fr; asm volatile("" : "+v"(r2)); const unsigned off2 = (unsigned)r2 * DM + c0;
+#pragma unroll
+                for (int q = 0; q < 4; ++q) rn[q] = *(const f32x4*)(rbase + off2 + (q >> 1) * HALF + (q & 1) * 16); }
+            int r = ai * HALF + wr * 64 + m * 16 + fr; asm volatile("" : "+v"(r));
+            const unsigned off = (unsigned)r * DM + c0, offx = (unsigned)r * LDX + c0;
+            float s = 0.f;
+#pragma unroll
+            for (int bj = 0; bj < 2; ++bj)
+#pragma unroll
+                for (int n = 0; n < 2; ++n) { const f32x4 v = rv[bj * 2 + n] + acc[ai][bj][m][n];
+                    *(f32x4*)(X + (size_t)u.row0 * DM + off + bj * HALF + n * 16) = v;
+                    s += (v[0] * v[0] + v[1] * v[1]) + (v[2] * v[2] + v[3] * v[3]);
+                    if (write_xb) { u32x2 w; w.x = cvt_pk_bf16(v[0], v[1]); w.y = cvt_pk_bf16(v[2], v[3]); *(u32x2*)(XB + (size_t)u.row0 * LDX + offx + bj * HALF + n * 16) = w; } }
+            s += __shfl_xor(s, 16); s += __shfl_xor(s, 32);
+            if (fq == 0) unsafeAtomicAdd(ssq + u.row0 + r, s);
+#pragma unroll
+            for (int q = 0; q < 4; ++q) rv[q] = rn[q];
+        }
     }
 };
 
@@ -288,7 +313,7 @@
     return v;
 }
 
-__device__ __forceinline__ void p0_item(const float* W, int K, int N, const float* g, bf16* WT, int k0, int n0, int drow0, LAS float* scr, int lane) {
+__device__ __forceinline__ void p0_item(const float* W, int K, int N, const float* g, bf16* WT, int ldw, int k0, int n0, int drow0, LAS float* scr, int lane) {
     const int n4 = (lane & 7) * 4;
 #pragma unroll
     for (int i = 0; i < 8; ++i) { const int kk = (lane >> 3) + 8 * i;
@@ -300,7 +325,7 @@
 #pragma unroll
     for (int j = 0; j < 4; ++j) { const int n = (lane >> 3) + 8 * j; const LAS float* s = scr + (8 * c) * 33 + n;
         u32x4 o; o.x = cvt_pk_bf16(s[0 * 33], s[1 * 33]); o.y = cvt_pk_bf16(s[2 * 33], s[3 * 33]); o.z = cvt_pk_bf16(s[4 * 33], s[5 * 33]); o.w = cvt_pk_bf16(s[6 * 33], s[7 * 33]);
-        *(u32x4*)(WT + (size_t)(drow0 + n) * K + k0 + 8 * c) = o; }
+        *(u32x4*)(WT + (size_t)(drow0 + n) * ldw + k0 + 8 * c) = o; }
     LDS_WAIT(); asm volatile("" ::: "memory");
 }
 struct WJob { const float* W; const float* g; bf16* WT; int K, N, mode; };
@@ -347,8 +372,9 @@
     for (int r = 0; r < 16; ++r) pmax = fmaxf(pmax, p1[r]);
     { auto rr = __builtin_amdgcn_permlane32_swap(__float_as_uint(pmax), __float_as_uint(pmax), false, false);
       pmax = fmaxf(__uint_as_float(rr[0]), __uint_as_float(rr[1])); }
-    const float mn = fmaxf(m_reg, pmax);
-    alpha = __builtin_amdgcn_exp2f(m_reg - mn); m_reg = mn;
+    if (__all(pmax - m_reg <= 6.0f)) { alpha = 1.0f; }
+    else { const float mn_ = fmaxf(m_reg, pmax); alpha = __builtin_amdgcn_exp2f(m_reg - mn_); m_reg = mn_; }
+    const float mn = m_reg;
 #pragma unroll
     for (int r = 0; r < 16; ++r) p0[r] = __builtin_amdgcn_exp2f(p0[r] - mn);
 #pragma unroll
@@ -367,6 +393,132 @@
     u32x4 w = {r0[0], r1[0], r0[1], r1[1]}; OUT = *reinterpret_cast<bf16x8*>(&w); } while (0)
     PK4(p0, 0, pa0); PK4(p0, 8, pa1); PK4(p1, 0, pa2); PK4(p1, 8, pa3);
 #undef PK4
+}
+constexpr float SM_THR = 6.0f;
+__device__ __forceinline__ void softmax_far(f32x16& p0, f32x16& p1, const float b, float& m_reg, float& l_reg, float& alpha, bf16x8& pa0, bf16x8& pa1, bf16x8& pa2, bf16x8& pa3) {
+    float pmax = p0[0];
+#pragma unroll
+    for (int r = 1; r < 16; ++r) pmax = fmaxf(pmax, p0[r]);
+#pragma unroll
+    for (int r = 0; r < 16; ++r) pmax = fmaxf(pmax, p1[r]);
+    { auto rr = __builtin_amdgcn_permlane32_swap(__float_as_uint(pmax), __float_as_uint(pmax), false, false);
+      pmax = fmaxf(__uint_as_float(rr[0]), __uint_as_float(rr[1])); }
+    const float pm = fmaf(pmax, ATT_C, b);
+    if (__all(pm - m_reg <= SM_THR)) { alpha = 1.0f; }
+    else { const float mn = fmaxf(m_reg, pm); alpha = __builtin_amdgcn_exp2f(m_reg - mn); m_reg = mn; }
+    const float c = b - m_reg;
+#pragma unroll
+    for (int r = 0; r < 16; ++r) p0[r] = __builtin_amdgcn_exp2f(fmaf(p0[r], ATT_C, c));
+#pragma unroll
+    for (int r = 0; r < 16; ++r) p1[r] = __builtin_amdgcn_exp2f(fmaf(p1[r], ATT_C, c));
+    float ps = 0.f;
+#pragma unroll
+    for (int r = 0; r < 16; ++r) ps += p0[r];
+#pragma unroll
+    for (int r = 0; r < 16; ++r) ps += p1[r];
+    { auto rr = __builtin_amdgcn_permlane32_swap(__float_as_uint(ps), __float_as_uint(ps), false, false);
+      ps = __uint_as_float(rr[0]) + __uint_as_float(rr[1]); }
+    l_reg = l_reg * alpha + ps;
+#define PK4(P, BASE, OUT) do { unsigned a0 = cvt_pk_bf16(P[BASE + 0], P[BASE + 1]), a1 = cvt_pk_bf16(P[BASE + 2], P[BASE + 3]);   \
+    unsigned b0 = cvt_pk_bf16(P[BASE + 4], P[BASE + 5]), b1 = cvt_pk_bf16(P[BASE + 6], P[BASE + 7]);                              \
+    auto r0 = __builtin_amdgcn_permlane32_swap(a0, b0, false, false); auto r1 = __builtin_amdgcn_permlane32_swap(a1, b1, false, false); \
+    u32x4 w = {r0[0], r1[0], r0[1], r1[1]}; OUT = *reinterpret_cast<bf16x8*>(&w); } while (0)
+    PK4(p0, 0, pa0); PK4(p0, 8, pa1); PK4(p1, 0, pa2); PK4(p1, 8, pa3);
+#undef PK4
+}
+__device__ __forceinline__ bf16x8 lds_rd128(unsigned a) { bf16x8 r; asm volatile("ds_read_b128 %0, %1" : "=&v"(r) : "v"(a) : "memory"); return r; }
+__device__ __forceinline__ void qkt_h(f32x16& p, const LAS unsigned char* Ks32, const bf16x8 (&qr)[8], int r32, int hi) {
+    p = (f32x16){0.f, 0.f, 0.f, 0.f, 0.f, 0.f, 0.f, 0.f, 0.f, 0.f, 0.f, 0.f, 0.f, 0.f, 0.f, 0.f};
+    const unsigned kb = (unsigned)(uintptr_t)Ks32 + (unsigned)r32 * 256u; const unsigned sw = (unsigned)(r32 & 7) << 4, h16 = (unsigned)hi * 16u;
+#define KA(d0) (kb + ((((unsigned)(d0)) * 32u + h16) ^ sw))
+#define WTK(N, F) asm volatile("s_waitcnt lgkmcnt(" #N ")" : "+v"(F) :: "memory")
+#define MMK(F, d0) p = __builtin_amdgcn_mfma_f32_32x32x16_bf16(F, qr[d0], p, 0, 0, 0)
+    bf16x8 f0 = lds_rd128(KA(0)), f1 = lds_rd128(KA(1)), f2 = lds_rd128(KA(2));
+    WTK(2, f0); MMK(f0, 0); f0 = lds_rd128(KA(3));
+    WTK(2, f1); MMK(f1, 1); f1 = lds_rd128(KA(4));
+    WTK(2, f2); MMK(f2, 2); f2 = lds_rd128(KA(5));
+    WTK(2, f0); MMK(f0, 3); f0 = lds_rd128(KA(6));
+    WTK(2, f1); MMK(f1, 4); f1 = lds_rd128(KA(7));
+    WTK(2, f2); MMK(f2, 5);
+    WTK(1, f0); MMK(f0, 6);
+    WTK(0, f1); MMK(f1, 7);
+#undef KA
+#undef WTK
+#undef MMK
+}
+#define PK4H(P, BASE, OUT) do { unsigned a0_ = cvt_pk_bf16(P[BASE + 0], P[BASE + 1]), a1_ = cvt_pk_bf16(P[BASE + 2], P[BASE + 3]);   \
+    unsigned b0_ = cvt_pk_bf16(P[BASE + 4], P[BASE + 5]), b1_ = cvt_pk_bf16(P[BASE + 6], P[BASE + 7]);                              \
+    auto r0_ = __builtin_amdgcn_permlane32_swap(a0_, b0_, false, false); auto r1_ = __builtin_amdgcn_permlane32_swap(a1_, b1_, false, false); \
+    u32x4 w_ = {r0_[0], r1_[0], r0_[1], r1_[1]}; OUT = *reinterpret_cast<bf16x8*>(&w_); } while (0)
+__device__ __forceinline__ void sm_tail_h(f32x16& p, const float alpha, float& l_reg, bf16x8& pa0, bf16x8& pa1) {
+#pragma unroll
+    for (int r = 0; r < 16; ++r) p[r] = __builtin_amdgcn_exp2f(p[r]);
+    float ps = 0.f;
+#pragma unroll
+    for (int r = 0; r < 16; ++r) ps += p[r];
+    { auto rr = __builtin_amdgcn_permlane32_swap(__float_as_uint(ps), __float_as_uint(ps), false, false);
+      ps = __uint_as_float(rr[0]) + __uint_as_float(rr[1]); }
+    l_reg = l_reg * alpha + ps;
+    PK4H(p, 0, pa0); PK4H(p, 8, pa1);
+}
+__device__ __forceinline__ float rowmax_h(const f32x16& p) {
+    float pmax = p[0];
+#pragma unroll
+    for (int r = 1; r < 16; ++r) pmax = fmaxf(pmax, p[r]);
+    auto rr = __builtin_amdgcn_permlane32_swap(__float_as_uint(pmax), __float_as_uint(pmax), false, false);
+    return fmaxf(__uint_as_float(rr[0]), __uint_as_float(rr[1]));
+}
+__device__ __forceinline__ float sm_decide(const float pm, float& m_reg) {
+    if (__all(pm - m_reg <= SM_THR)) return 1.0f;
+    const float mn = fmaxf(m_reg, pm); const float alpha = __builtin_amdgcn_exp2f(m_reg - mn); m_reg = mn; return alpha;
+}
+__device__ __forceinline__ void softmax_far_h(f32x16& p, const float b, float& m_reg, float& l_reg, float& alpha, bf16x8& pa0, bf16x8& pa1) {
+    const float pm = fmaf(rowmax_h(p), ATT_C, b);
+    alpha = sm_decide(pm, m_reg);
+    const float c = b - m_reg;
+#pragma unroll
+    for (int r = 0; r < 16; ++r) p[r] = fmaf(p[r], ATT_C, c);
+    sm_tail_h(p, alpha, l_reg, pa0, pa1);
+}
+__device__ __forceinline__ void softmax_near_h(f32x16& p, float& m_reg, float& l_reg, float& alpha, bf16x8& pa0, bf16x8& pa1) {
+    alpha = sm_decide(rowmax_h(p), m_reg);
+#pragma unroll
+    for (int r = 0; r < 16; ++r) p[r] = p[r] - m_reg;
+    sm_tail_h(p, alpha, l_reg, pa0, pa1);
+}
+template <int D0, int NCB, int HF> __device__ __forceinline__ void pv_half(f32x16& od, unsigned vb, bf16x8 pa0, bf16x8 pa1) {
+#define VRO(ks, half) (D0 * 512 + (ks) * (NCB * 1024) + (half) * (NCB * 512))
+    const s16x4 l0 = tr_read<VRO(2 * HF, 0)>(vb), h0 = tr_read<VRO(2 * HF, 1)>(vb), l1 = tr_read<VRO(2 * HF + 1, 0)>(vb), h1 = tr_read<VRO(2 * HF + 1, 1)>(vb);
+#undef VRO
+    asm volatile("s_waitcnt lgkmcnt(0)" ::: "memory"); SBAR();
+#define PK(L, H) (bf16x8){L[0], L[1], L[2], L[3], H[0], H[1], H[2], H[3]}
+    od = __builtin_amdgcn_mfma_f32_32x32x16_bf16(pa0, PK(l0, h0), od, 0, 0, 0);
+    od = __builtin_amdgcn_mfma_f32_32x32x16_bf16(pa1, PK(l1, h1), od, 0, 0, 0);
+#undef PK
+}
+template <int HF> __device__ __forceinline__ void pv_half8(f32x16 (&o)[8], unsigned vb, bf16x8 pa0, bf16x8 pa1) {
+#define VRO(d0, ks, half) ((d0) * 512 + (ks) * (8 * 1024) + (half) * (8 * 512))
+#define RD4(d0, A, B, C, D) do { A = tr_read<VRO(d0, 2 * HF, 0)>(vb); B = tr_read<VRO(d0, 2 * HF, 1)>(vb); C = tr_read<VRO(d0, 2 * HF + 1, 0)>(vb); D = tr_read<VRO(d0, 2 * HF + 1, 1)>(vb); } while (0)
+#define PK(L, H) (bf16x8){L[0], L[1], L[2], L[3], H[0], H[1], H[2], H[3]}
+#define MM(d0, A, B, C, D) do { o[d0] = __builtin_amdgcn_mfma_f32_32x32x16_bf16(pa0, PK(A, B), o[d0], 0, 0, 0); o[d0] = __builtin_amdgcn_mfma_f32_32x32x16_bf16(pa1, PK(C, D), o[d0], 0, 0, 0); } while (0)
+#define WT4(A, B, C, D) asm volatile("s_waitcnt lgkmcnt(4)" : "+v"(A), "+v"(B), "+v"(C), "+v"(D) :: "memory")
+#define WT0(A, B, C, D) asm volatile("s_waitcnt lgkmcnt(0)" : "+v"(A), "+v"(B), "+v"(C), "+v"(D) :: "memory")
+    s16x4 a0, a1, a2, a3, b0, b1, b2, b3;
+    RD4(0, a0, a1, a2, a3);
+    RD4(1, b0, b1, b2, b3); WT4(a0, a1, a2, a3); MM(0, a0, a1, a2, a3);
+    RD4(2, a0, a1, a2, a3); WT4(b0, b1, b2, b3); MM(1, b0, b1, b2, b3);
+    RD4(3, b0, b1, b2, b3); WT4(a0, a1, a2, a3); MM(2, a0, a1, a2, a3);
+    RD4(4, a0, a1, a2, a3); WT4(b0, b1, b2, b3); MM(3, b0, b1, b2, b3);
+    RD4(5, b0, b1, b2, b3); WT4(a0, a1, a2, a3); MM(4, a0, a1, a2, a3);
+    RD4(6, a0, a1, a2, a3); WT4(b0, b1, b2, b3); MM(5, b0, b1, b2, b3);
+    RD4(7, b0, b1, b2, b3); WT4(a0, a1, a2, a3); MM(6, a0, a1, a2, a3);
+    WT0(b0, b1, b2, b3); MM(7, b0, b1, b2, b3);
+#undef VRO
+#undef RD4
+#undef PK
+#undef MM
+#undef WT4
+#undef WT0
 }
 __device__ __forceinline__ void k_src(int b, int& row, int& col) { row = b >> 8; const int cb = (b & 255) ^ ((row & 7) << 4); col = cb >> 1; }
 template <int NCB> __device__ __forceinline__ void v_src(int b, int& key, int& col) {
@@ -398,6 +550,10 @@
 #define PH_MASK 0x1FFF
 #endif
 #define IN(k) ((PH_MASK >> (k)) & 1)
+#ifndef REP_PHASE
+#define REP_PHASE -1
+#endif
+#define REPS(k) _Pragma("unroll 1") for (int rep_ = 0; rep_ < ((REP_PHASE) == (k) ? 2 : 1); ++rep_)
 #define SEAM(k) do { if (IN(k) && IN((k) + 1)) { XcdBarrier b_; b_.bar = (unsigned*)KWS() + CW_BAR; b_.x = xb_xcc_id(); b_.st = MISC + 8; xcd_barrier(b_); } } while (0)
 #define P_XPROMPT KIN(0)
 #define P_XSAMPLE KIN(1)
@@ -405,7 +561,7 @@
 #define P_X KOUT()
 #define P_WS(off) ((bf16*)(KWS() + (off)))
 
-    if (IN(0)) {
+    if (IN(0)) REPS(0) {
         const float* x_prompt = KIN(0); const float* x_sample = KIN(1); const float* norm_mix = KIN(2); const float* norm_ffn = KIN(3);
         const float* w_in_even = KIN(4); const float* w_out_even = KIN(6); const float* w_in_odd = KIN(7); const float* w_out_odd = KIN(13);
         const float* w_gate = KIN(15); const float* w_up = KIN(16); const float* w_down = KIN(17);
@@ -435,7 +591,7 @@
                 else { r -= ID; j = WJob{w_down + WFF, nullptr, WD1, FF, DM, 0}; }
                 const int nblk = j.N / 32, kb = r / nblk, nb = r % nblk, n0 = nb * 32;
                 const int drow0 = j.mode == 0 ? n0 : (256 * (n0 >> 7) + (n0 & 127) + (j.mode == 2 ? 128 : 0));
-                p0_item(j.W, j.K, j.N, j.g, j.WT, kb * 64, n0, drow0, scr, p0lane);
+                p0_item(j.W, j.K, j.N, j.g, j.WT, j.K == DM ? LDX : j.K, kb * 64, n0, drow0, scr, p0lane);
             }
         }
         for (int m = gw; m < NTOK; m += NGW) {
@@ -444,7 +600,7 @@
 #pragma unroll 4
             for (int j = 0; j < 16; ++j) { const f32x4 v = *(const f32x4*)(xr + j * 256 + p0lane * 4);
                 s += (v[0] * v[0] + v[1] * v[1]) + (v[2] * v[2] + v[3] * v[3]);
-                u32x2 w; w.x = cvt_pk_bf16(v[0], v[1]); w.y = cvt_pk_bf16(v[2], v[3]); *(u32x2*)(XB + (size_t)m * DM + j * 256 + p0lane * 4) = w; }
+                u32x2 w; w.x = cvt_pk_bf16(v[0], v[1]); w.y = cvt_pk_bf16(v[2], v[3]); *(u32x2*)(XB + (size_t)m * LDX + j * 256 + p0lane * 4) = w; }
             s = wave_sum(s);
             if (p0lane == 0) ssq[m] = s;
         }
@@ -476,15 +632,15 @@
     }
     SEAM(0);
 
-    if (IN(1)) {
+    if (IN(1)) REPS(1) {
         unsigned char* ws = KWS(); float* ssq = (float*)(ws + WS_CTL + CTL_SSQ); bf16* XB = (bf16*)(ws + WS_XB); bf16* WIE = (bf16*)(ws + WS_WIE); bf16* PROJ = (bf16*)(ws + WS_PROJ);
-        gm::GridOrder S; S.init(NTOK, EVEN_IN, F.G, (int)blockIdx.x, XB, (size_t)DM * 2, WIE, (size_t)DM * 2, PROJ, EVEN_IN, 2);
+        gm::GridOrder S; S.init(NTOK, EVEN_IN, F.G, (int)blockIdx.x, XB, (size_t)LDX * 2, WIE, (size_t)LDX * 2, PROJ, EVEN_IN, 2);
         gm::EpiBf16 E{ssq, 1.0f};
-        gm::gemm_phase(F.lds, F.wave, DM, DM, DM, S, E);
+        gm::gemm_phase(F.lds, F.wave, DM, LDX, LDX, S, E);
     }
     SEAM(1);
 
-    if (IN(2)) {
+    if (IN(2)) REPS(2) {
         unsigned char* ws = KWS(); bf16* PROJ = (bf16*)(ws + WS_PROJ); bf16* VT = (bf16*)(ws + WS_VT); bf16* MIX = (bf16*)(ws + WS_MIX);
         bf16* FC = (bf16*)((unsigned char*)KOUT() + DO_FC); const float* rpb_na = KIN(5);
         {
@@ -557,18 +713,18 @@
                     pv_one<0, 4>(o[0], vb, pa0, pa1, pa2, pa3); pv_one<1, 4>(o[1], vb, pa0, pa1, pa2, pa3); pv_one<2, 4>(o[2], vb, pa0, pa1, pa2, pa3); pv_one<3, 4>(o[3], vb, pa0, pa1, pa2, pa3);
                 }
                 if (hi == 0) wsl[32 + r32] = l_reg; LDS_WAIT();
-                bf16* Ow = MIX + (size_t)(si.row0 + r * 64 + c0) * DM + h * 128 + r32;
+                bf16* Ow = MIX + (size_t)(si.row0 + r * 64 + c0) * LDX + h * 128 + r32;
 #pragma unroll
                 for (int rr = 0; rr < 16; ++rr) { const int orow = crow(rr, hi); const float rl = __builtin_amdgcn_rcpf(wsl[32 + orow]);
 #pragma unroll
-                    for (int d = 0; d < 4; ++d) Ow[(size_t)orow * DM + d * 32] = (bf16)(cvt_pk_bf16(o[d][rr] * rl, 0.f) & 0xffffu); }
+                    for (int d = 0; d < 4; ++d) Ow[(size_t)orow * LDX + d * 32] = (bf16)(cvt_pk_bf16(o[d][rr] * rl, 0.f) & 0xffffu); }
             }
             __syncthreads();
         }
     }
     SEAM(2);
 
-    if (IN(3)) {
+    if (IN(3)) REPS(3) {
         unsigned char* ws = KWS(); bf16* VT = (bf16*)(ws + WS_VT); bf16* MIX = (bf16*)(ws + WS_MIX);
         unsigned char* outb = (unsigned char*)KOUT(); bf16* A8 = (bf16*)(outb + DO_A8); bf16* A2 = (bf16*)(outb + DO_A2);
         {
@@ -578,7 +734,7 @@
                     const int xcd = c & 7, j = c >> 3; return fill(u, i, 4 * xcd + (j >> 3), j & 7); }
                 __device__ __forceinline__ bool fill(gm::Unit& u, int q, int pm, int pn) const {
                     u.A = (const char*)(A8 + (size_t)pm * 256 * 16384); u.B = (const char*)(VT + (size_t)4096 * (q * 8192) + (size_t)pn * 256 * 16384);
-                    u.ldc = DM; u.row0 = 0; u.col0 = 0; u.C = (char*)(MIX + (size_t)(q * 8192 + pm * 256) * DM + 2048 + pn * 256); return true; } };
+                    u.ldc = LDX; u.row0 = 0; u.col0 = 0; u.C = (char*)(MIX + (size_t)(q * 8192 + pm * 256) * LDX + 2048 + pn * 256); return true; } };
             Sch S{F.G, (int)blockIdx.x, A8, VT, MIX};
             gm::EpiBf16 E{nullptr, 1.0f / 2048.0f};
             gm::gemm_phase(F.lds, F.wave, 16384, 16384, 16384, S, E);
@@ -591,7 +747,7 @@
                     else { const int L = i * G + c; if (L >= 256) return false; q = L >> 6; pm = (L >> 3) & 7; pn = L & 7; }
                     const int row0 = NTOK_P + q * 2048;
                     u.A = (const char*)(A2 + (size_t)pm * 256 * 4096); u.B = (const char*)(VT + (size_t)4096 * row0 + (size_t)pn * 256 * 4096);
-                    u.ldc = DM; u.row0 = 0; u.col0 = 0; u.C = (char*)(MIX + (size_t)(row0 + pm * 256) * DM + 2048 + pn * 256); return true; } };
+                    u.ldc = LDX; u.row0 = 0; u.col0 = 0; u.C = (char*)(MIX + (size_t)(row0 + pm * 256) * LDX + 2048 + pn * 256); return true; } };
             Sch S{F.G, (int)blockIdx.x, A2, VT, MIX};
             gm::EpiBf16 E{nullptr, 1.0f / 1024.0f};
             gm::gemm_phase(F.lds, F.wave, 4096, 4096, 4096, S, E);
@@ -599,29 +755,29 @@
     }
     SEAM(3);
 
-    if (IN(4)) {
+    if (IN(4)) REPS(4) {
         unsigned char* ws = KWS(); float* ssq = (float*)(ws + WS_CTL + CTL_SSQ); bf16* XB = (bf16*)(ws + WS_XB); bf16* MIX = (bf16*)(ws + WS_MIX); bf16* HMID = (bf16*)(ws + WS_PROJ); bf16* PROJ = HMID;
         float* X = KOUT(); const float* x_prompt = KIN(0); const float* x_sample = KIN(1);
         bf16* WOE = (bf16*)(ws + WS_WOE); bf16* WIO = (bf16*)(ws + WS_WIO); bf16* WOO = (bf16*)(ws + WS_WOO);
         bf16* WGU0 = (bf16*)(ws + WS_WGU0); bf16* WGU1 = (bf16*)(ws + WS_WGU1); bf16* WD0 = (bf16*)(ws + WS_WD0); bf16* WD1 = (bf16*)(ws + WS_WD1);
         (void)ssq; (void)XB; (void)MIX; (void)HMID; (void)PROJ; (void)X; (void)x_prompt; (void)x_sample; (void)WOE; (void)WIO; (void)WOO; (void)WGU0; (void)WGU1; (void)WD0; (void)WD1;
-        gm::GridOrder S; S.init(NTOK, DM, F.G, (int)blockIdx.x, MIX, (size_t)DM * 2, WOE, (size_t)DM * 2, X, DM, 4);
+        gm::GridOrder S; S.init(NTOK, DM, F.G, (int)blockIdx.x, MIX, (size_t)LDX * 2, WOE, (size_t)LDX * 2, X, DM, 4);
         gm::EpiResid E{x_prompt, x_sample, 1, X, XB, ssq + NTOK, 1};
-        gm::gemm_phase(F.lds, F.wave, DM, DM, DM, S, E);
+        gm::gemm_phase(F.lds, F.wave, DM, LDX, LDX, S, E);
     }
     SEAM(4);
-    if (IN(5)) {
+    if (IN(5)) REPS(5) {
         unsigned char* ws = KWS(); float* ssq = (float*)(ws + WS_CTL + CTL_SSQ); bf16* XB = (bf16*)(ws + WS_XB); bf16* MIX = (bf16*)(ws + WS_MIX); bf16* HMID = (bf16*)(ws + WS_PROJ); bf16* PROJ = HMID;
         float* X = KOUT(); const float* x_prompt = KIN(0); const float* x_sample = KIN(1);
         bf16* WOE = (bf16*)(ws + WS_WOE); bf16* WIO = (bf16*)(ws + WS_WIO); bf16* WOO = (bf16*)(ws + WS_WOO);
         bf16* WGU0 = (bf16*)(ws + WS_WGU0); bf16* WGU1 = (bf16*)(ws + WS_WGU1); bf16* WD0 = (bf16*)(ws + WS_WD0); bf16* WD1 = (bf16*)(ws + WS_WD1);
         (void)ssq; (void)XB; (void)MIX; (void)HMID; (void)PROJ; (void)X; (void)x_prompt; (void)x_sample; (void)WOE; (void)WIO; (void)WOO; (void)WGU0; (void)WGU1; (void)WD0; (void)WD1;
-        gm::GridOrder S; S.init(NTOK, 2 * FF, F.G, (int)blockIdx.x, XB, (size_t)DM * 2, WGU0, (size_t)DM * 2, HMID, FF, 2);
+        gm::GridOrder S; S.init(NTOK, 2 * FF, F.G, (int)blockIdx.x, XB, (size_t)LDX * 2, WGU0, (size_t)LDX * 2, HMID, FF, 2);
         gm::EpiSwiglu E{ssq + NTOK, HMID};
-        gm::gemm_phase(F.lds, F.wave, DM, DM, DM, S, E);
+        gm::gemm_phase(F.lds, F.wave, DM, LDX, LDX, S, E);
     }
     SEAM(5);
-    if (IN(6)) {
+    if (IN(6)) REPS(6) {
         unsigned char* ws = KWS(); float* ssq = (float*)(ws + WS_CTL + CTL_SSQ); bf16* XB = (bf16*)(ws + WS_XB); bf16* MIX = (bf16*)(ws + WS_MIX); bf16* HMID = (bf16*)(ws + WS_PROJ); bf16* PROJ = HMID;
         float* X = KOUT(); const float* x_prompt = KIN(0); const float* x_sample = KIN(1);
         bf16* WOE = (bf16*)(ws + WS_WOE); bf16* WIO = (bf16*)(ws + WS_WIO); bf16* WOO = (bf16*)(ws + WS_WOO);
@@ -632,33 +788,38 @@
         gm::gemm_phase(F.lds, F.wave, FF, FF, FF, S, E);
     }
     SEAM(6);
-    if (IN(7)) {
+    if (IN(7)) REPS(7) {
         unsigned char* ws = KWS(); float* ssq = (float*)(ws + WS_CTL + CTL_SSQ); bf16* XB = (bf16*)(ws + WS_XB); bf16* MIX = (bf16*)(ws + WS_MIX); bf16* HMID = (bf16*)(ws + WS_PROJ); bf16* PROJ = HMID;
         float* X = KOUT(); const float* x_prompt = KIN(0); const float* x_sample = KIN(1);
         bf16* WOE = (bf16*)(ws + WS_WOE); bf16* WIO = (bf16*)(ws + WS_WIO); bf16* WOO = (bf16*)(ws + WS_WOO);
         bf16* WGU0 = (bf16*)(ws + WS_WGU0); bf16* WGU1 = (bf16*)(ws + WS_WGU1); bf16* WD0 = (bf16*)(ws + WS_WD0); bf16* WD1 = (bf16*)(ws + WS_WD1);
         (void)ssq; (void)XB; (void)MIX; (void)HMID; (void)PROJ; (void)X; (void)x_prompt; (void)x_sample; (void)WOE; (void)WIO; (void)WOO; (void)WGU0; (void)WGU1; (void)WD0; (void)WD1;
-        gm::GridOrder S; S.init(NTOK, ODD_IN, F.G, (int)blockIdx.x, XB, (size_t)DM * 2, WIO, (size_t)DM * 2, PROJ, ODD_IN, 2);
+        gm::GridOrder S; S.init(NTOK, ODD_IN, F.G, (int)blockIdx.x, XB, (size_t)LDX * 2, WIO, (size_t)LDX * 2, PROJ, ODD_IN, 2);
         gm::EpiBf16 E{ssq + 2 * NTOK, 1.0f};
-        gm::gemm_phase(F.lds, F.wave, DM, DM, DM, S, E);
+        gm::gemm_phase(F.lds, F.wave, DM, LDX, LDX, S, E);
     }
     SEAM(7);
 
-    if (IN(8)) {
+    if (IN(8)) REPS(8) {
         unsigned char* ws = KWS(); bf16* PROJ = (bf16*)(ws + WS_PROJ); bf16* MIX = (bf16*)(ws + WS_MIX); const unsigned* ctl = (const unsigned*)ws;
         const float* subln_w = KIN(12); const float* t5_bias = KIN(14);
-        const int w = F.wave, lane = lane_id_opaque(), tid = w * 64 + lane, r32 = lane & 31, hi = lane >> 5, mp = w >> 2, wq = w & 3;
+        const int w = F.wave, mp = w >> 2, wq = w & 3;
         LAS float* tab = (LAS float*)(F.lds + EX_TAB);
         LAS float* wsl = (LAS float*)(F.lds + EX_WS) + w * 64;
-        const float lam = ((const float*)ctl)[CW_LAM];
         const int NU = 3072;
         for (int uix = 0; ; ++uix) {
-            int U;
-            if (F.G == 256) { if (uix >= 12) break; U = uix < 8 ? F.vcu * 8 + uix : 2048 + F.vcu * 4 + (uix - 8); }
-            else { U = uix * F.G + F.vcu; if (U >= NU) break; }
             int q, h, qb;
-            if (U < 2048) { q = U >> 10; const int t = U & 1023; h = t >> 6; qb = t & 63; } else { const int t2 = U - 2048; q = 2 + (t2 >> 8); const int t = t2 & 255; h = t >> 4; qb = t & 15; }
+            if (F.G == 256) {
+                if (uix >= 12) break;
+                const int xv = F.vcu >> 5, lw = F.vcu & 31;
+                if (uix < 8) { const int pair = xv * 4 + (uix >> 1); q = pair >> 4; h = pair & 15; qb = lw * 2 + (uix & 1); }
+                else { const int pair = xv * 8 + (uix - 8) * 2 + (lw >> 4); q = 2 + (pair >> 4); h = pair & 15; qb = lw & 15; }
+            } else {
+                const int U = uix * F.G + F.vcu; if (U >= NU) break;
+                if (U < 2048) { q = U >> 10; const int t = U & 1023; h = t >> 6; qb = t & 63; } else { const int t2 = U - 2048; q = 2 + (t2 >> 8); const int t = t2 & 255; h = t >> 4; qb = t & 15; }
+            }
             const SeqInfo si = seq_info(q); const int NT = si.S >> 6;
+            const int lane = lane_id_opaque(), tid = w * 64 + lane, r32 = lane & 31, hi = lane >> 5;
             __syncthreads();
             for (int e = tid; e < 257; e += 512) { const int rel = e - 128; const int n = rel < 0 ? -rel : rel; int bk = rel > 0 ? 16 : 0;
                 if (n < 8) bk += n; else { int lg = 2 + (31 - __builtin_clz((unsigned)(n * n))); bk += lg > 15 ? 15 : lg; }
@@ -671,52 +832,65 @@
             float m_reg = -1e30f, l_reg = 0.f; f32x16 o[8];
 #pragma unroll
             for (int d = 0; d < 8; ++d) o[d] = (f32x16){0.f, 0.f, 0.f, 0.f, 0.f, 0.f, 0.f, 0.f, 0.f, 0.f, 0.f, 0.f, 0.f, 0.f, 0.f, 0.f};
-            const bf16* kvbase = PROJ + (size_t)si.row0 * ODD_IN + h * 256;
-#define DA_DMA(tile, bsel) do { const bf16* tb_ = kvbase + (size_t)((tile) * 64) * ODD_IN; LAS unsigned char* dst_ = F.lds + (bsel) * 65536 + w * 8192; \
-            int ln_ = lane; asm volatile("" : "+v"(ln_));     \
-            _Pragma("unroll") for (int j_ = 0; j_ < 8; ++j_) { const int pc_ = w * 8 + j_; int row_, col_; \
-                if (pc_ < 32) { k_src((pc_ & 15) * 1024 + ln_ * 16, row_, col_); col_ += 4096 + (pc_ >> 4) * 128; } else { v_src<8>((pc_ - 32) * 1024 + ln_ * 16, row_, col_); col_ += 8192; } \
-                glds16(tb_ + (unsigned)(row_ * ODD_IN + col_), dst_ + j_ * 1024); } } while (0)
-            DA_DMA(0, 0); VM_WAIT(); __syncthreads();
-            for (int j = 0; j < NT; ++j) {
-                const int bsel = j & 1;
-                if (j + 1 < NT) DA_DMA(j + 1, bsel ^ 1);
-                const LAS unsigned char* Kl = F.lds + bsel * 65536 + mp * 16384;
-                const unsigned vb = (unsigned)(uintptr_t)(F.lds + bsel * 65536 + 32768) + v_rd_base(lane);
-                f32x16 p0, p1; qkt(p0, p1, Kl, qr, r32, hi);
-                const int relb = 64 * j - (qpos0 + r32) + 128 + 4 * hi;
-                SBAR();
-#pragma unroll
-                for (int g4 = 0; g4 < 4; ++g4) {
-#pragma unroll
-                    for (int r4 = 0; r4 < 4; ++r4) { const int rr = g4 * 4 + r4;
-                        { int ix = relb + (rr & 3) + 8 * (rr >> 2); ix = ix < 0 ? 0 : (ix > 256 ? 256 : ix); p0[rr] = fmaf(p0[rr], ATT_C, tab[ix]); }
-                        { int ix = relb + 32 + (rr & 3) + 8 * (rr >> 2); ix = ix < 0 ? 0 : (ix > 256 ? 256 : ix); p1[rr] = fmaf(p1[rr], ATT_C, tab[ix]); } }
-                    SBAR();
+            constexpr unsigned LDB = ODD_IN * 2;
+            unsigned offA, offB;
+            if (w < 4) { offA = (unsigned)(lane >> 4) * LDB + (unsigned)(((lane & 15) ^ ((lane >> 4) & 7)) << 4); offB = (unsigned)(lane >> 4) * LDB + (unsigned)(((lane & 15) ^ ((4 + (lane >> 4)) & 7)) << 4); }
+            else { const int t = (lane & 31) >> 2; offA = (unsigned)((t & 3) + 8 * (t >> 2)) * LDB + (unsigned)(32 * hi + 8 * (lane & 3)) * 2u; offB = offA; }
+            const char* kvbase = (const char*)(PROJ + (size_t)si.row0 * ODD_IN + h * 256);
+            const int NS = si.S >> 5;
+#define DA_DMA(step) do { const int st_ = (step) < NS ? (step) : NS - 1;      \
+            const char* tb_ = kvbase + (size_t)(st_ * 32) * LDB; LAS unsigned char* dst_ = F.lds + ((step) & 3) * 32768 + w * 4096; \
+            if (w < 4) { const char* t2_ = tb_ + (size_t)(4 * (w & 1)) * 4 * LDB + (4096 + (w >> 1) * 128) * 2; \
+                _Pragma("unroll") for (int j_ = 0; j_ < 4; ++j_) glds16(t2_ + (size_t)j_ * 4 * LDB + ((j_ & 1) ? offB : offA), dst_ + j_ * 1024); } \
+            else { const char* t2_ = tb_ + (size_t)(4 * ((w - 4) & 1) + 16 * ((w - 4) >> 1)) * LDB + 8192 * 2; \
+                _Pragma("unroll") for (int j_ = 0; j_ < 4; ++j_) glds16(t2_ + 128 * j_ + offA, dst_ + j_ * 1024); } } while (0)
+            DA_DMA(0); DA_DMA(1);
+            __syncthreads();
+            const float bfarL = __builtin_bit_cast(float, __builtin_amdgcn_readfirstlane(__builtin_bit_cast(int, tab[0])));
+            const float bfarR = __builtin_bit_cast(float, __builtin_amdgcn_readfirstlane(__builtin_bit_cast(int, tab[256])));
+#define DA_QS(s_) do { \
+                f32x16 p; LDS_WAIT(); qkt_h(p, F.lds + ((s_) & 3) * 32768 + mp * 8192, qr, r32, hi); \
+                const int relmin = 32 * (s_) - (qpos0 + 31), relmax = 32 * (s_) + 31 - qpos0;     \
+                SBAR(); \
+                if (relmax <= -128 || relmin >= 128) { softmax_far_h(p, relmax <= -128 ? bfarL : bfarR, m_reg, l_reg, alpha, pa0, pa1); } \
+                else { const int relb = 32 * (s_) - (qpos0 + r32) + 128 + 4 * hi; \
+                    _Pragma("unroll") for (int g4 = 0; g4 < 2; ++g4) { \
+                        _Pragma("unroll") for (int r8 = 0; r8 < 8; ++r8) { const int rr = g4 * 8 + r8; int ix = relb + (rr & 3) + 8 * (rr >> 2); ix = ix < 0 ? 0 : (ix > 256 ? 256 : ix); p[rr] = fmaf(p[rr], ATT_C, tab[ix]); } \
+                        SBAR(); } \
+                    softmax_near_h(p, m_reg, l_reg, alpha, pa0, pa1); } \
+                SBAR(); \
+                if (__any(alpha < 1.f)) { \
+                    if (hi == 0) wsl[r32] = alpha; LDS_WAIT(); \
+                    _Pragma("unroll") for (int g4 = 0; g4 < 4; ++g4) { \
+                        _Pragma("unroll") for (int r4 = 0; r4 < 4; ++r4) { const int rr = g4 * 4 + r4; const float a = wsl[crow(rr, hi)]; \
+                            _Pragma("unroll") for (int d = 0; d < 8; ++d) o[d][rr] *= a; } \
+                        SBAR(); } } \
+                SBAR(); } while (0)
+#define DA_PV(s_) do { LDS_WAIT(); pv_half8<0>(o, (unsigned)(uintptr_t)(F.lds + ((s_) & 3) * 32768 + 16384) + v_rd_base(lane), pa0, pa1); } while (0)
+#define DA_SYNC() do { asm volatile("s_waitcnt vmcnt(4)" ::: "memory"); __builtin_amdgcn_s_barrier(); asm volatile("" ::: "memory"); } while (0)
+            float alpha; bf16x8 pa0, pa1;
+            if (mp == 0) {
+                for (int s_ = 0; s_ < NS; ++s_) {
+                    DA_SYNC(); DA_DMA(s_ + 2);
+                    DA_QS(s_); DA_PV(s_);
                 }
-                float alpha; bf16x8 pa0, pa1, pa2, pa3;
-                softmax_tile(p0, p1, m_reg, l_reg, alpha, pa0, pa1, pa2, pa3);
-                SBAR();
-                if (__any(alpha < 1.f)) {
-                    if (hi == 0) wsl[r32] = alpha; LDS_WAIT();
-#pragma unroll
-                    for (int g4 = 0; g4 < 4; ++g4) {
-#pragma unroll
-                        for (int r4 = 0; r4 < 4; ++r4) { const int rr = g4 * 4 + r4; const float a = wsl[crow(rr, hi)];
-#pragma unroll
-                            for (int d = 0; d < 8; ++d) o[d][rr] *= a; }
-                        SBAR();
-                    }
+            } else {
+                DA_SYNC(); DA_DMA(2);
+                DA_QS(0);
+                for (int s_ = 1; s_ < NS; ++s_) {
+                    DA_SYNC(); DA_DMA(s_ + 2);
+                    DA_PV(s_ - 1); SBAR(); DA_QS(s_);
                 }
-                SBAR();
-                pv_one<0, 8>(o[0], vb, pa0, pa1, pa2, pa3); pv_one<1, 8>(o[1], vb, pa0, pa1, pa2, pa3); pv_one<2, 8>(o[2], vb, pa0, pa1, pa2, pa3); pv_one<3, 8>(o[3], vb, pa0, pa1, pa2, pa3);
-                pv_one<4, 8>(o[4], vb, pa0, pa1, pa2, pa3); pv_one<5, 8>(o[5], vb, pa0, pa1, pa2, pa3); pv_one<6, 8>(o[6], vb, pa0, pa1, pa2, pa3); pv_one<7, 8>(o[7], vb, pa0, pa1, pa2, pa3);
-                VM_WAIT(); __syncthreads();
+                DA_PV(NS - 1);
             }
+            VM_WAIT(); __syncthreads();
+#undef DA_QS
+#undef DA_PV
+#undef DA_SYNC
 #undef DA_DMA
             if (hi == 0) wsl[32 + r32] = l_reg; LDS_WAIT();
             LAS float* xch = (LAS float*)(F.lds + wq * 32768);
-            const float lsc = mp ? lam : 1.0f;
+            const float lsc = mp ? ((const float*)ctl)[CW_LAM] : 1.0f;
 #pragma unroll
             for (int rr = 0; rr < 16; ++rr) { const float rl = __builtin_amdgcn_rcpf(wsl[32 + crow(rr, hi)]) * lsc;
 #pragma unroll
@@ -736,10 +910,10 @@
 #pragma unroll
                     for (int rr = 0; rr < 16; ++rr) o[d][rr] -= xch[(d * 16 + rr) * 64 + lane];
                     SBAR(); }
-                bf16* Ow = MIX + (size_t)(si.row0 + qpos0) * DM + h * 256 + r32;
                 float gw_[8];
 #pragma unroll
                 for (int d = 0; d < 8; ++d) gw_[d] = subln_w[d * 32 + r32] * (1.0f - LAM_INIT);
+                LAS unsigned short* img = (LAS unsigned short*)(F.lds + wq * 32768);
 #pragma unroll
                 for (int rr = 0; rr < 16; ++rr) { float s = 0.f;
 #pragma unroll
@@ -747,37 +921,42 @@
                     s += __shfl_xor(s, 1); s += __shfl_xor(s, 2); s += __shfl_xor(s, 4); s += __shfl_xor(s, 8); s += __shfl_xor(s, 16);
                     const float rs_ = __builtin_amdgcn_rsqf(s * (1.0f / 256.0f) + SUBLN_EPS);
 #pragma unroll
-                    for (int d = 0; d < 8; ++d) Ow[(size_t)crow(rr, hi) * DM + d * 32] = (bf16)(cvt_pk_bf16(o[d][rr] * rs_ * gw_[d], 0.f) & 0xffffu);
+                    for (int d = 0; d < 8; ++d) img[crow(rr, hi) * 256 + d * 32 + r32] = (unsigned short)(cvt_pk_bf16(o[d][rr] * rs_ * gw_[d], 0.f) & 0xffffu);
                     if ((rr & 3) == 3) SBAR(); }
+                LDS_WAIT();
+                bf16* Ob = MIX + (size_t)(si.row0 + qpos0) * LDX + h * 256;
+#pragma unroll
+                for (int i = 0; i < 16; ++i) { const int row = 2 * i + hi; const u32x4 v = *(const LAS u32x4*)(img + row * 256 + r32 * 8);
+                    *(u32x4*)(Ob + (size_t)row * LDX + r32 * 8) = v; }
             }
         }
         __syncthreads();
     }
     SEAM(8);
 
-    if (IN(9)) {
+    if (IN(9)) REPS(9) {
         unsigned char* ws = KWS(); float* ssq = (float*)(ws + WS_CTL + CTL_SSQ); bf16* XB = (bf16*)(ws + WS_XB); bf16* MIX = (bf16*)(ws + WS_MIX); bf16* HMID = (bf16*)(ws + WS_PROJ); bf16* PROJ = HMID;
         float* X = KOUT(); const float* x_prompt = KIN(0); const float* x_sample = KIN(1);
         bf16* WOE = (bf16*)(ws + WS_WOE); bf16* WIO = (bf16*)(ws + WS_WIO); bf16* WOO = (bf16*)(ws + WS_WOO);
         bf16* WGU0 = (bf16*)(ws + WS_WGU0); bf16* WGU1 = (bf16*)(ws + WS_WGU1); bf16* WD0 = (bf16*)(ws + WS_WD0); bf16* WD1 = (bf16*)(ws + WS_WD1);
         (void)ssq; (void)XB; (void)MIX; (void)HMID; (void)PROJ; (void)X; (void)x_prompt; (void)x_sample; (void)WOE; (void)WIO; (void)WOO; (void)WGU0; (void)WGU1; (void)WD0; (void)WD1;
-        gm::GridOrder S; S.init(NTOK, DM, F.G, (int)blockIdx.x, MIX, (size_t)DM * 2, WOO, (size_t)DM * 2, X, DM, 4);
+        gm::GridOrder S; S.init(NTOK, DM, F.G, (int)blockIdx.x, MIX, (size_t)LDX * 2, WOO, (size_t)LDX * 2, X, DM, 4);
         gm::EpiResid E{x_prompt, x_sample, 0, X, XB, ssq + 3 * NTOK, 1};
-        gm::gemm_phase(F.lds, F.wave, DM, DM, DM, S, E);
+        gm::gemm_phase(F.lds, F.wave, DM, LDX, LDX, S, E);
     }
     SEAM(9);
-    if (IN(10)) {
+    if (IN(10)) REPS(10) {
         unsigned char* ws = KWS(); float* ssq = (float*)(ws + WS_CTL + CTL_SSQ); bf16* XB = (bf16*)(ws + WS_XB); bf16* MIX = (bf16*)(ws + WS_MIX); bf16* HMID = (bf16*)(ws + WS_PROJ); bf16* PROJ = HMID;
         float* X = KOUT(); const float* x_prompt = KIN(0); const float* x_sample = KIN(1);
         bf16* WOE = (bf16*)(ws + WS_WOE); bf16* WIO = (bf16*)(ws + WS_WIO); bf16* WOO = (bf16*)(ws + WS_WOO);
         bf16* WGU0 = (bf16*)(ws + WS_WGU0); bf16* WGU1 = (bf16*)(ws + WS_WGU1); bf16* WD0 = (bf16*)(ws + WS_WD0); bf16* WD1 = (bf16*)(ws + WS_WD1);
         (void)ssq; (void)XB; (void)MIX; (void)HMID; (void)PROJ; (void)X; (void)x_prompt; (void)x_sample; (void)WOE; (void)WIO; (void)WOO; (void)WGU0; (void)WGU1; (void)WD0; (void)WD1;
-        gm::GridOrder S; S.init(NTOK, 2 * FF, F.G, (int)blockIdx.x, XB, (size_t)DM * 2, WGU1, (size_t)DM * 2, HMID, FF, 2);
+        gm::GridOrder S; S.init(NTOK, 2 * FF, F.G, (int)blockIdx.x, XB, (size_t)LDX * 2, WGU1, (size_t)LDX * 2, HMID, FF, 2);
         gm::EpiSwiglu E{ssq + 3 * NTOK, HMID};
-        gm::gemm_phase(F.lds, F.wave, DM, DM, DM, S, E);
+        gm::gemm_phase(F.lds, F.wave, DM, LDX, LDX, S, E);
     }
     SEAM(10);
-    if (IN(11)) {
+    if (IN(11)) REPS(11) {
         unsigned char* ws = KWS(); float* ssq = (float*)(ws + WS_CTL + CTL_SSQ); bf16* XB = (bf16*)(ws + WS_XB); bf16* MIX = (bf16*)(ws + WS_MIX); bf16* HMID = (bf16*)(ws + WS_PROJ); bf16* PROJ = HMID;
         float* X = KOUT(); const float* x_prompt = KIN(0); const float* x_sample = KIN(1);
         bf16* WOE = (bf16*)(ws + WS_WOE); bf16* WIO = (bf16*)(ws + WS_WIO); bf16* WOO = (bf16*)(ws + WS_WOO);
@@ -788,7 +967,7 @@
         gm::gemm_phase(F.lds, F.wave, FF, FF, FF, S, E);
     }
     SEAM(11);
-    if (IN(12)) {
+    if (IN(12)) REPS(12) {
         float* X = KOUT(); const float* norm_final = KIN(18); float* ssq = (float*)(KWS() + WS_CTL + CTL_SSQ);
         const int gw = F.vcu * 8 + F.wave, NGW = F.G * 8, fl = lane_id_opaque();
         for (int m = gw; m < NTOK; m += NGW) {
```

Measured after the change: 21.07 ms. 1.04x faster.
